# Performance work log

Hardware: AMD Instinct MI355X
Metric: run time of the kernel (lower is better)

## Reference

```python
"""Hybrid decoder trunk: 4 pre-RMSNorm residual layers followed by a final RMSNorm.

Even layers: sliding-window GQA with per-head attention sinks (mixer A) and native sparse
attention with compressed / selected / sliding branches (mixer B) run as parallel head groups
behind ONE combined input projection and ONE output projection (outputs concatenated over heads).
Odd layers: forgetting attention (FoX) over all heads.
Every layer: squared-ReLU MLP channel mixer. A and B logits carry a T5 relative-position bias
from one table shared by all layers; FoX heads use only their forget-gate decay.

Input  x: (BATCH, SEQ, D_MODEL) float32.  Output: (BATCH, SEQ, D_MODEL).
"""
import math
import jax, jax.numpy as jnp
from jax import lax
import numpy as np

D_MODEL = 2048
BATCH = 4
SEQ = 4096
DEPTH = 4

HEAD_DIM = 64
N_MIX_HEADS = D_MODEL // HEAD_DIM
A_Q_HEADS = N_MIX_HEADS // 2
A_KV_HEADS = A_Q_HEADS // 4
A_WINDOW = 128
B_Q_HEADS = N_MIX_HEADS - A_Q_HEADS
B_KV_HEADS = 2
NSA_CMP_LEN = 32
NSA_CMP_STRIDE = 16
NSA_CMP_HIDDEN = 4 * HEAD_DIM
NSA_SEL_LEN = 64
NSA_TOP_N = 16
NSA_WINDOW = 512
NSA_FORCE_SCORE = 1.0e4
C_HEADS = N_MIX_HEADS
D_FF = 4 * D_MODEL
REL_BUCKETS = 32
REL_MAX_DIST = 1024
REL_HEADS = A_Q_HEADS + B_Q_HEADS
Q_BLOCK = 128
RMS_EPS = 1e-6
ATTN_SCALE = HEAD_DIM ** -0.5
EVEN_SIZES = (A_Q_HEADS * HEAD_DIM, A_KV_HEADS * HEAD_DIM, A_KV_HEADS * HEAD_DIM, B_Q_HEADS * HEAD_DIM) + (B_KV_HEADS * HEAD_DIM,) * 6 + (3 * B_Q_HEADS,)
EVEN_IN = sum(EVEN_SIZES)
EVEN_MIX = (A_Q_HEADS + B_Q_HEADS) * HEAD_DIM
C_MIX = C_HEADS * HEAD_DIM
ODD_IN = 3 * C_MIX + C_HEADS


def rms_norm(x, g):
    xf = x.astype(jnp.float32)
    y = xf * lax.rsqrt(jnp.mean(xf * xf, axis=-1, keepdims=True) + RMS_EPS)
    return (y * g.astype(jnp.float32)).astype(x.dtype)


def rel_bucket(dist):
    n = jnp.maximum(dist, 0)
    max_exact = REL_BUCKETS // 2
    nf = jnp.maximum(n, 1).astype(jnp.float32)
    large = max_exact + (jnp.log(nf / max_exact) / math.log(REL_MAX_DIST / max_exact) * (REL_BUCKETS - max_exact)).astype(jnp.int32)
    return jnp.where(n < max_exact, n, jnp.minimum(large, REL_BUCKETS - 1))


def head_bias(tab, dist, g, r):
    b = tab[rel_bucket(dist)]
    return jnp.moveaxis(b, -1, 0).reshape(g, r, *dist.shape)


def masked_softmax(s, mask):
    s = jnp.where(mask, s.astype(jnp.float32), -jnp.inf)
    m = jnp.max(s, axis=-1, keepdims=True)
    m = jnp.where(jnp.isfinite(m), m, 0.0)
    e = jnp.exp(s - m)
    return e / jnp.maximum(jnp.sum(e, axis=-1, keepdims=True), 1e-30)


def sink_softmax(s, mask, sink):
    s = jnp.where(mask, s.astype(jnp.float32), -jnp.inf)
    m = jnp.maximum(jnp.max(s, axis=-1, keepdims=True), sink)
    e = jnp.exp(s - m)
    return e / (jnp.sum(e, axis=-1, keepdims=True) + jnp.exp(sink - m))


def swa_sink_attention(q, k, v, sinks, tab):
    B, T = q.shape[0], q.shape[1]
    G, R = A_KV_HEADS, A_Q_HEADS // A_KV_HEADS
    nb = T // Q_BLOCK
    n_prev = -(-A_WINDOW // Q_BLOCK)
    n_keys = (n_prev + 1) * Q_BLOCK

    def band(t):
        tp = jnp.pad(t, ((0, 0), (n_prev * Q_BLOCK, 0), (0, 0), (0, 0)))
        parts = [tp[:, j * Q_BLOCK:j * Q_BLOCK + T].reshape(B, nb, Q_BLOCK, G, HEAD_DIM) for j in range(n_prev + 1)]
        return jnp.concatenate(parts, axis=2)

    kb, vb = band(k), band(v)
    qb = q.reshape(B, nb, Q_BLOCK, G, R, HEAD_DIM)
    kk = jnp.arange(n_keys)
    dist = jnp.arange(Q_BLOCK)[:, None] + n_prev * Q_BLOCK - kk[None, :]
    kpos = jnp.arange(nb)[:, None] * Q_BLOCK - n_prev * Q_BLOCK + kk[None, :]
    mask = ((dist >= 0) & (dist < A_WINDOW))[None] & (kpos >= 0)[:, None, :]
    s = jnp.einsum('bnqgrd,bnkgd->bgrnqk', qb, kb) * ATTN_SCALE
    s = s.astype(jnp.float32) + head_bias(tab, dist, G, R)[:, :, None]
    p = sink_softmax(s, mask, sinks.astype(jnp.float32).reshape(G, R, 1, 1, 1))
    o = jnp.einsum('bgrnqk,bnkgd->bnqgrd', p.astype(v.dtype), vb)
    return o.reshape(B, T, A_Q_HEADS * HEAD_DIM)


def nsa_compress(kv, pe, w1, w2):
    T = kv.shape[1]
    n_cmp = (T - NSA_CMP_LEN) // NSA_CMP_STRIDE + 1
    idx = (jnp.arange(n_cmp) * NSA_CMP_STRIDE)[:, None] + jnp.arange(NSA_CMP_LEN)[None, :]
    blocks = kv[:, idx] + pe[None, None, :, None, :]
    hid = jax.nn.gelu(jnp.einsum('bnlgd,ldf->bngf', blocks, w1.reshape(NSA_CMP_LEN, HEAD_DIM, NSA_CMP_HIDDEN)))
    return jnp.einsum('bngf,fd->bngd', hid, w2)


def nsa_attention(q, k_c, v_c, k_s, v_s, k_w, v_w, gates, tab):
    B, T = q.shape[0], q.shape[1]
    G, R = B_KV_HEADS, B_Q_HEADS // B_KV_HEADS
    nb = T // Q_BLOCK
    NC = k_c.shape[1]
    NS = T // NSA_SEL_LEN
    top_n = min(NSA_TOP_N, NS)
    cstart = jnp.arange(NC) * NSA_CMP_STRIDE
    cend = cstart + NSA_CMP_LEN - 1
    sstart = jnp.arange(NS) * NSA_SEL_LEN
    overlap = ((cstart[:, None] < sstart[None, :] + NSA_SEL_LEN) & (cstart[:, None] + NSA_CMP_LEN > sstart[None, :])).astype(jnp.float32)
    tab_g = jnp.transpose(tab.reshape(REL_BUCKETS, G, R), (1, 0, 2))
    g_ids = jnp.arange(G)[None, :, None, None]
    ks_blk = jnp.transpose(k_s.reshape(B, NS, NSA_SEL_LEN, G, HEAD_DIM), (0, 3, 1, 2, 4))
    vs_blk = jnp.transpose(v_s.reshape(B, NS, NSA_SEL_LEN, G, HEAD_DIM), (0, 3, 1, 2, 4))
    kw_pad = jnp.pad(k_w, ((0, 0), (NSA_WINDOW, 0), (0, 0), (0, 0)))
    vw_pad = jnp.pad(v_w, ((0, 0), (NSA_WINDOW, 0), (0, 0), (0, 0)))
    take_blocks = jax.vmap(jax.vmap(lambda blk, ix: blk[ix]))
    q_blocks = jnp.transpose(q.reshape(B, nb, Q_BLOCK, G, R, HEAD_DIM), (1, 0, 2, 3, 4, 5))
    g_blocks = jnp.transpose(gates.reshape(B, nb, Q_BLOCK, G, R, 3), (1, 0, 2, 3, 4, 5))
    blk_ids = jnp.arange(NS)

    def one_block(args):
        i, qb, gb = args
        qpos = i * Q_BLOCK + jnp.arange(Q_BLOCK)
        dc = qpos[:, None] - cend[None, :]
        s_c = jnp.einsum('bqgrd,bcgd->bgrqc', qb, k_c) * ATTN_SCALE
        p_c = masked_softmax(s_c.astype(jnp.float32) + head_bias(tab, dc, G, R), dc >= 0)
        o_c = jnp.einsum('bgrqc,bcgd->bqgrd', p_c.astype(v_c.dtype), v_c)
        imp = jnp.einsum('bgrqc,cs->bgqs', p_c, overlap)
        cur = qpos // NSA_SEL_LEN
        forced = (blk_ids[None, :] == 0) | (blk_ids[None, :] == cur[:, None]) | (blk_ids[None, :] == cur[:, None] - 1)
        future = sstart[None, :] > qpos[:, None]
        imp = jnp.where(future, -jnp.inf, jnp.where(forced, NSA_FORCE_SCORE, imp))
        top_val, top_idx = lax.top_k(imp, top_n)
        n_sel = top_n * NSA_SEL_LEN
        ks = take_blocks(ks_blk, top_idx).reshape(B, G, Q_BLOCK, n_sel, HEAD_DIM)
        vs = take_blocks(vs_blk, top_idx).reshape(B, G, Q_BLOCK, n_sel, HEAD_DIM)
        kpos_s = (top_idx[..., None] * NSA_SEL_LEN + jnp.arange(NSA_SEL_LEN)).reshape(B, G, Q_BLOCK, n_sel)
        ds = qpos[None, None, :, None] - kpos_s
        mask_s = jnp.repeat(jnp.isfinite(top_val), NSA_SEL_LEN, axis=-1) & (ds >= 0)
        bias_s = jnp.moveaxis(tab_g[g_ids, rel_bucket(ds)], -1, 2)
        s_s = jnp.einsum('bqgrd,bgqkd->bgrqk', qb, ks) * ATTN_SCALE
        p_s = masked_softmax(s_s.astype(jnp.float32) + bias_s, mask_s[:, :, None])
        o_s = jnp.einsum('bgrqk,bgqkd->bqgrd', p_s.astype(vs.dtype), vs)
        kw = lax.dynamic_slice_in_dim(kw_pad, i * Q_BLOCK, Q_BLOCK + NSA_WINDOW, axis=1)
        vw = lax.dynamic_slice_in_dim(vw_pad, i * Q_BLOCK, Q_BLOCK + NSA_WINDOW, axis=1)
        kpos_w = i * Q_BLOCK - NSA_WINDOW + jnp.arange(Q_BLOCK + NSA_WINDOW)
        dw = qpos[:, None] - kpos_w[None, :]
        mask_w = (dw >= 0) & (dw < NSA_WINDOW) & (kpos_w >= 0)[None, :]
        s_w = jnp.einsum('bqgrd,bkgd->bgrqk', qb, kw) * ATTN_SCALE
        p_w = masked_softmax(s_w.astype(jnp.float32) + head_bias(tab, dw, G, R), mask_w)
        o_w = jnp.einsum('bgrqk,bkgd->bqgrd', p_w.astype(vw.dtype), vw)
        g = jax.nn.sigmoid(gb.astype(jnp.float32)).astype(qb.dtype)
        o = g[..., 0:1] * o_c + g[..., 1:2] * o_s + g[..., 2:3] * o_w
        return o.reshape(B, Q_BLOCK, B_Q_HEADS * HEAD_DIM)

    out = lax.map(one_block, (jnp.arange(nb), q_blocks, g_blocks))
    return jnp.transpose(out, (1, 0, 2, 3)).reshape(B, T, B_Q_HEADS * HEAD_DIM)


def forgetting_attention(q, k, v, f_logit):
    B, T, H = q.shape[0], q.shape[1], q.shape[2]
    nb = T // Q_BLOCK
    c = jnp.moveaxis(jnp.cumsum(jax.nn.log_sigmoid(f_logit.astype(jnp.float32)), axis=1), 1, 2)
    q_blocks = jnp.transpose(q.reshape(B, nb, Q_BLOCK, H, HEAD_DIM), (1, 0, 2, 3, 4))
    c_blocks = jnp.transpose(c.reshape(B, H, nb, Q_BLOCK), (2, 0, 1, 3))
    kpos = jnp.arange(T)

    def one_block(args):
        i, qb, cq = args
        qpos = i * Q_BLOCK + jnp.arange(Q_BLOCK)
        s = jnp.einsum('bqhd,bkhd->bhqk', qb, k).astype(jnp.float32) * ATTN_SCALE
        s = s + cq[..., None] - c[:, :, None, :]
        p = masked_softmax(s, kpos[None, :] <= qpos[:, None])
        return jnp.einsum('bhqk,bkhd->bqhd', p.astype(v.dtype), v)

    out = lax.map(one_block, (jnp.arange(nb), q_blocks, c_blocks))
    return jnp.transpose(out, (1, 0, 2, 3, 4)).reshape(B, T, H * HEAD_DIM)


def even_mixer(h, w_in, w_out, sinks, pe_k, pe_v, ck_w1, ck_w2, cv_w1, cv_w2, rel_bias):
    B, T = h.shape[0], h.shape[1]
    splits = [int(s) for s in np.cumsum(EVEN_SIZES)[:-1]]
    qa, ka, va, qb, kc, vc, ksl, vsl, kwn, vwn, gt = jnp.split(h @ w_in, splits, axis=-1)
    heads = lambda t, n: t.reshape(B, T, n, HEAD_DIM)
    a_out = swa_sink_attention(heads(qa, A_Q_HEADS), heads(ka, A_KV_HEADS), heads(va, A_KV_HEADS), sinks, rel_bias[:, :A_Q_HEADS])
    k_cmp = nsa_compress(heads(kc, B_KV_HEADS), pe_k, ck_w1, ck_w2)
    v_cmp = nsa_compress(heads(vc, B_KV_HEADS), pe_v, cv_w1, cv_w2)
    b_out = nsa_attention(heads(qb, B_Q_HEADS), k_cmp, v_cmp, heads(ksl, B_KV_HEADS), heads(vsl, B_KV_HEADS), heads(kwn, B_KV_HEADS), heads(vwn, B_KV_HEADS), gt, rel_bias[:, A_Q_HEADS:])
    return jnp.concatenate([a_out, b_out], axis=-1) @ w_out


def odd_mixer(h, w_in, w_out, f_bias):
    B, T = h.shape[0], h.shape[1]
    q, k, v, f = jnp.split(h @ w_in, [C_MIX, 2 * C_MIX, 3 * C_MIX], axis=-1)
    heads = lambda t: t.reshape(B, T, C_HEADS, HEAD_DIM)
    return forgetting_attention(heads(q), heads(k), heads(v), f + f_bias) @ w_out


def setup_inputs(seed: int = 0) -> dict:
    key = jax.random.key(seed)
    ks = jax.random.split(key, 20)
    ne = (DEPTH + 1) // 2
    no = DEPTH // 2
    nrm = lambda k, shape, scale: jax.random.normal(k, shape, jnp.float32) * scale
    flat_cmp = NSA_CMP_LEN * HEAD_DIM
    return {
        'x': nrm(ks[0], (BATCH, SEQ, D_MODEL), 1.0),
        'rel_bias': nrm(ks[1], (REL_BUCKETS, REL_HEADS), 0.3),
        'norm_mix': 1.0 + nrm(ks[2], (DEPTH, D_MODEL), 0.05),
        'norm_ffn': 1.0 + nrm(ks[3], (DEPTH, D_MODEL), 0.05),
        'norm_final': 1.0 + nrm(ks[4], (D_MODEL,), 0.05),
        'w_in_even': nrm(ks[5], (ne, D_MODEL, EVEN_IN), D_MODEL ** -0.5),
        'w_out_even': nrm(ks[6], (ne, EVEN_MIX, D_MODEL), EVEN_MIX ** -0.5),
        'a_sinks': nrm(ks[7], (ne, A_Q_HEADS), 0.5),
        'nsa_pe_k': nrm(ks[8], (ne, NSA_CMP_LEN, HEAD_DIM), 0.1),
        'nsa_pe_v': nrm(ks[9], (ne, NSA_CMP_LEN, HEAD_DIM), 0.1),
        'nsa_cmp_k_w1': nrm(ks[10], (ne, flat_cmp, NSA_CMP_HIDDEN), flat_cmp ** -0.5),
        'nsa_cmp_k_w2': nrm(ks[11], (ne, NSA_CMP_HIDDEN, HEAD_DIM), NSA_CMP_HIDDEN ** -0.5),
        'nsa_cmp_v_w1': nrm(ks[12], (ne, flat_cmp, NSA_CMP_HIDDEN), flat_cmp ** -0.5),
        'nsa_cmp_v_w2': nrm(ks[13], (ne, NSA_CMP_HIDDEN, HEAD_DIM), NSA_CMP_HIDDEN ** -0.5),
        'w_in_odd': nrm(ks[14], (no, D_MODEL, ODD_IN), D_MODEL ** -0.5),
        'w_out_odd': nrm(ks[15], (no, C_MIX, D_MODEL), C_MIX ** -0.5),
        'fox_fgate_b': 3.0 + nrm(ks[16], (no, C_HEADS), 0.5),
        'w_ffn_up': nrm(ks[17], (DEPTH, D_MODEL, D_FF), D_MODEL ** -0.5),
        'w_ffn_down': nrm(ks[18], (DEPTH, D_FF, D_MODEL), D_FF ** -0.5),
    }


def reference(x, rel_bias, norm_mix, norm_ffn, norm_final, w_in_even, w_out_even, a_sinks, nsa_pe_k, nsa_pe_v, nsa_cmp_k_w1, nsa_cmp_k_w2, nsa_cmp_v_w1, nsa_cmp_v_w2, w_in_odd, w_out_odd, fox_fgate_b, w_ffn_up, w_ffn_down):
    for layer in range(DEPTH):
        h = rms_norm(x, norm_mix[layer])
        if layer % 2 == 0:
            e = layer // 2
            x = x + even_mixer(h, w_in_even[e], w_out_even[e], a_sinks[e], nsa_pe_k[e], nsa_pe_v[e], nsa_cmp_k_w1[e], nsa_cmp_k_w2[e], nsa_cmp_v_w1[e], nsa_cmp_v_w2[e], rel_bias)
        else:
            o = layer // 2
            x = x + odd_mixer(h, w_in_odd[o], w_out_odd[o], fox_fgate_b[o])
        h = rms_norm(x, norm_ffn[layer])
        u = jax.nn.relu(h @ w_ffn_up[layer])
        x = x + (u * u) @ w_ffn_down[layer]
    return rms_norm(x, norm_final)
```

## Files before the change

### kernel.hip

```cpp
#include <hip/hip_runtime.h>
#include <hip/hip_cooperative_groups.h>
#include <cstdio>
#include <cstdint>
#include <cmath>
namespace cg = cooperative_groups;
__device__ __forceinline__ int mk_ltid() { int t = threadIdx.x; asm volatile("" : "+v"(t)); return t; }
__device__ __forceinline__ int mk_bid() { int t = blockIdx.x; asm volatile("" : "+s"(t)); return t; }
__device__ __forceinline__ int mk_grid() { int t = gridDim.x; asm volatile("" : "+s"(t)); return t; }
namespace pg8 {
#define PG8_LAS __attribute__((address_space(3)))
typedef unsigned short bf16_t;
typedef short bf16x8 __attribute__((ext_vector_type(8)));
typedef float f32x4 __attribute__((ext_vector_type(4)));
typedef unsigned u32x4 __attribute__((ext_vector_type(4)));
constexpr int BM = 256, BK = 64, HALF = 128, HTB = HALF * BK * 2  , STAGE_BYTES = 8 * HTB, NXCD = 8, WGM = 8;

__host__ __device__ __forceinline__ int lds_byte(int r, int c) { const int st = (r >> 4) * 2 + (c >> 5), rr = r & 15, cc = c & 31, ob = rr * 64 + cc * 2; return st * 1024 + (ob ^ (((ob >> 9) & 1) << 5)); }
__host__ __device__ __forceinline__ void stage_rc(int b, int& R, int& C) { const int st = b / 1024, sb = b % 1024, swz = sb ^ (((sb >> 9) & 1) << 5); R = (st >> 1) * 16 + swz / 64; C = (st & 1) * 32 + (swz % 64) / 2; }
__host__ __device__ __forceinline__ int perm32(int rho) { const int n = rho >> 4, i = rho & 15; return 8 * (i >> 2) + 4 * n + (i & 3); }

struct Unit { int pm, pn; };
struct Gemm { const bf16_t* A; const bf16_t* Bt; int M, N, K; };

struct StaticOrder {
    int nM, nN, nwg, G, c;
    __host__ __device__ void init(int M, int N, int G_, int c_) { nM = M / BM; nN = N / BM; nwg = nM * nN; G = G_; c = c_; }
    __host__ __device__ bool next(int i, Unit& u) const {
        const long L = (long)i * G + c; if (L >= nwg) return false;
        int wgid = (int)L; { const int q = nwg / NXCD, r = nwg % NXCD, xcd = wgid % NXCD, off = wgid / NXCD; wgid = (xcd < r ? xcd * (q + 1) : r * (q + 1) + (xcd - r) * q) + off; }
        const int nig = WGM * nN, gid = wgid / nig, fm = gid * WGM, gsz = (nM - fm) < WGM ? (nM - fm) : WGM;
        u.pm = fm + ((wgid % nig) % gsz); u.pn = (wgid % nig) / gsz; return true;
    }
    __device__ __forceinline__ void a_ready(const Unit&) const {}
    __device__ __forceinline__ void done(const Unit&) const {}
};

__device__ __forceinline__ unsigned cvt_pk_bf16(float lo, float hi) { unsigned r; asm volatile("v_cvt_pk_bf16_f32 %0, %1, %2" : "=v"(r) : "v"(lo), "v"(hi)); return r; }
typedef float f32x2 __attribute__((ext_vector_type(2)));
template <int ACT  > struct EpiBf16 {
    static constexpr bool PERM = true, AFTER_DRAIN = false;
    bf16_t* O; int ldc;
    __device__ __forceinline__ void operator()(const f32x4 (&acc)[2][2][4][2], const Unit& u, int wr, int wc, int fr, int fq) const {
        const int row0 = u.pm * BM + wr * 64 + fr; const int col0 = u.pn * BM + wc * 32 + 8 * fq;
#pragma unroll
        for (int ai = 0; ai < 2; ++ai)
#pragma unroll
            for (int m = 0; m < 4; ++m) { bf16_t* rowp = O + (size_t)(row0 + ai * HALF + m * 16) * ldc + col0;
#pragma unroll
                for (int bj = 0; bj < 2; ++bj) { f32x4 v0 = acc[ai][bj][m][0], v1 = acc[ai][bj][m][1];
                    if (ACT == 2) {
#pragma unroll
                        for (int e = 0; e < 4; ++e) { float a = v0[e] > 0.f ? v0[e] : 0.f; v0[e] = a * a; float b = v1[e] > 0.f ? v1[e] : 0.f; v1[e] = b * b; } }
                    u32x4 w; w.x = cvt_pk_bf16(v0[0], v0[1]); w.y = cvt_pk_bf16(v0[2], v0[3]); w.z = cvt_pk_bf16(v1[0], v1[1]); w.w = cvt_pk_bf16(v1[2], v1[3]);
                    *(u32x4*)(rowp + bj * HALF) = w; } }
    }
};
struct EpiRes {
    static constexpr bool PERM = false, AFTER_DRAIN = false;
    const float* base; float* out; int ldc;
    __device__ __forceinline__ void operator()(const f32x4 (&acc)[2][2][4][2], const Unit& u, int wr, int wc, int fr, int fq) const {
        const int row0 = u.pm * BM + wr * 64 + fr; const int col0 = u.pn * BM + wc * 32 + 4 * fq;
#pragma unroll
        for (int ai = 0; ai < 2; ++ai)
#pragma unroll
            for (int m = 0; m < 4; ++m) { const size_t off = (size_t)(row0 + ai * HALF + m * 16) * ldc + col0;
#pragma unroll
                for (int bj = 0; bj < 2; ++bj)
#pragma unroll
                    for (int n = 0; n < 2; ++n) { const f32x4 b = *(const f32x4*)(base + off + bj * HALF + n * 16); *(f32x4*)(out + off + bj * HALF + n * 16) = b + acc[ai][bj][m][n]; } }
    }
};
template <class Epi, class Sched, bool ALIGN_EPI = false, bool SP2 = false>
__device__ __forceinline__ void gemm_phase(PG8_LAS unsigned char* lds, const Gemm g, const Sched& S, const Epi& E) {
    const int tid = mk_ltid(), wid = __builtin_amdgcn_readfirstlane(tid >> 6), lane = tid & 63, wr = wid >> 2, wc = wid & 3, fr = lane & 15, fq = lane >> 4;
    const int K = g.K, nt = K / BK;
    unsigned voffA[2], voffB[2];
#pragma unroll
    for (int i = 0; i < 2; ++i) { int R, C; stage_rc(tid * 16 + i * 8192, R, C); const int Rb = Epi::PERM ? ((R & ~31) + perm32(R & 31)) : R;
        voffA[i] = (unsigned)(R * K + C) * 2u; voffB[i] = (unsigned)(Rb * K + C) * 2u; }
    const size_t kstep = (size_t)(BK * 2);
    const size_t hstep = (size_t)HALF * K * 2;
    const size_t tstep = 2 * hstep;
    const unsigned ldsw = (unsigned)wid * 1024u;
    const int aoff = lds_byte(wr * 64 + fr, fq * 8), boff = lds_byte(wc * 32 + fr, fq * 8);
#define PG8_SA(b, h) (((b) * 2 + (h)) * HTB)
#define PG8_SB(b, h) ((4 + (b) * 2 + (h)) * HTB)
#define PG8_STAGE(bufoff, gbase, voff) do { _Pragma("unroll") for (int _i = 0; _i < 2; ++_i) \
        __builtin_amdgcn_global_load_lds((const unsigned*)((const char*)(gbase) + (voff)[_i]), (PG8_LAS unsigned*)(lds + (bufoff) + ldsw + _i * 8192), 16, 0, 0); } while (0)
#define PG8_LDA(dst, b, h) do { _Pragma("unroll") for (int m = 0; m < 4; ++m) _Pragma("unroll") for (int k = 0; k < 2; ++k) dst[m][k] = *(const PG8_LAS bf16x8*)(lds + PG8_SA(b, h) + aoff + m * 2048 + k * 1024); } while (0)
#define PG8_LDB(dst, b, h) do { _Pragma("unroll") for (int n = 0; n < 2; ++n) _Pragma("unroll") for (int k = 0; k < 2; ++k) dst[n][k] = *(const PG8_LAS bf16x8*)(lds + PG8_SB(b, h) + boff + n * 2048 + k * 1024); } while (0)
#define PG8_MMA(ai, bj, At, Bt) do { __builtin_amdgcn_s_setprio(1); _Pragma("unroll") for (int m = 0; m < 4; ++m) _Pragma("unroll") for (int n = 0; n < 2; ++n) _Pragma("unroll") for (int k = 0; k < 2; ++k) \
        acc[ai][bj][m][n] = __builtin_amdgcn_mfma_f32_16x16x32_bf16(Bt[n][k], At[m][k], acc[ai][bj][m][n], 0, 0, 0); __builtin_amdgcn_s_setprio(0); } while (0)
#define PG8_WAIT_V(n) asm volatile("s_waitcnt vmcnt(" #n ")" ::: "memory")
#define PG8_WAIT_L(n) asm volatile("s_waitcnt lgkmcnt(" #n ")" ::: "memory")
#define PG8_BAR __builtin_amdgcn_s_barrier()
#define PG8_SCHED __builtin_amdgcn_sched_barrier(0)
    Unit cur, nxt; int ui = 0;
    if (!S.next(0, cur)) return;
    f32x4 acc[2][2][4][2];
#pragma unroll
    for (int a = 0; a < 2; ++a)
#pragma unroll
        for (int b = 0; b < 2; ++b)
#pragma unroll
            for (int m = 0; m < 4; ++m)
#pragma unroll
                for (int n = 0; n < 2; ++n) acc[a][b][m][n] = (f32x4){0.f, 0.f, 0.f, 0.f};
    bf16x8 At[4][2], B0[2][2], B1[2][2];
    const char* cA = (const char*)g.A + (size_t)cur.pm * tstep; const char* cB = (const char*)g.Bt + (size_t)cur.pn * tstep;
    S.a_ready(cur);
    if constexpr (SP2) {
        PG8_STAGE(PG8_SB(0, 0), cB, voffB); PG8_STAGE(PG8_SB(0, 1), cB + hstep, voffB); PG8_STAGE(PG8_SA(0, 0), cA, voffA); PG8_STAGE(PG8_SA(0, 1), cA + hstep, voffA);
        if (wr == 1) PG8_BAR;
        PG8_WAIT_V(2); PG8_BAR;
        PG8_STAGE(PG8_SB(1, 0), cB + kstep, voffB); PG8_STAGE(PG8_SA(1, 0), cA + kstep, voffA); PG8_STAGE(PG8_SB(1, 1), cB + hstep + kstep, voffB);
        PG8_WAIT_V(6); PG8_BAR;
    } else {
        PG8_STAGE(PG8_SB(0, 0), cB, voffB); PG8_STAGE(PG8_SA(0, 0), cA, voffA); PG8_STAGE(PG8_SB(0, 1), cB + hstep, voffB); PG8_STAGE(PG8_SA(0, 1), cA + hstep, voffA);
        if (wr == 1) PG8_BAR;
        PG8_WAIT_V(4); PG8_BAR;
        PG8_STAGE(PG8_SB(1, 0), cB + kstep, voffB); PG8_STAGE(PG8_SA(1, 0), cA + kstep, voffA); PG8_STAGE(PG8_SB(1, 1), cB + hstep + kstep, voffB);
        PG8_WAIT_V(6); PG8_BAR;
    }
    for (;;) {
        const bool has_next = S.next(ui + 1, nxt);
        const char* nA = has_next ? (const char*)g.A + (size_t)nxt.pm * tstep : cA; const char* nB = has_next ? (const char*)g.Bt + (size_t)nxt.pn * tstep : cB;
        for (int t = 0; t < nt; t += 2) {
            const bool last = (t == nt - 2);
            const char* a1 = cA + (size_t)(t + 1) * kstep;
            const char* a2 = last ? nA : cA + (size_t)(t + 2) * kstep; const char* b2 = last ? nB : cB + (size_t)(t + 2) * kstep;
            const char* a3 = a2 + kstep; const char* b3 = b2 + kstep;
            if (last && has_next) S.a_ready(nxt);
            if constexpr (SP2) {
            PG8_LDB(B0, 0, 0); PG8_LDB(B1, 0, 1); PG8_SCHED; PG8_LDA(At, 0, 0); PG8_STAGE(PG8_SA(1, 1), a1 + hstep, voffA);
            PG8_WAIT_V(8); PG8_WAIT_L(0); PG8_BAR; PG8_MMA(0, 0, At, B0); PG8_MMA(0, 1, At, B1); PG8_BAR; PG8_SCHED;
            PG8_LDA(At, 0, 1); PG8_STAGE(PG8_SB(0, 0), b2, voffB); PG8_STAGE(PG8_SB(0, 1), b2 + hstep, voffB); PG8_STAGE(PG8_SA(0, 0), a2, voffA);
            PG8_WAIT_V(8); PG8_WAIT_L(0); PG8_BAR; PG8_MMA(1, 0, At, B0); PG8_MMA(1, 1, At, B1); PG8_BAR; PG8_SCHED;
            PG8_LDB(B0, 1, 0); PG8_LDB(B1, 1, 1); PG8_SCHED; PG8_LDA(At, 1, 0); PG8_STAGE(PG8_SA(0, 1), a2 + hstep, voffA);
            PG8_WAIT_V(8); PG8_WAIT_L(0); PG8_BAR; PG8_MMA(0, 0, At, B0); PG8_MMA(0, 1, At, B1); PG8_BAR; PG8_SCHED;
            PG8_LDA(At, 1, 1); PG8_STAGE(PG8_SB(1, 0), b3, voffB); PG8_STAGE(PG8_SB(1, 1), b3 + hstep, voffB); PG8_STAGE(PG8_SA(1, 0), a3, voffA);
            PG8_WAIT_V(8); PG8_WAIT_L(0); PG8_BAR; PG8_MMA(1, 0, At, B0); PG8_MMA(1, 1, At, B1); PG8_BAR; PG8_SCHED;
            } else {
            PG8_LDB(B0, 0, 0); PG8_SCHED; PG8_LDA(At, 0, 0); PG8_STAGE(PG8_SA(1, 1), a1 + hstep, voffA);
            PG8_WAIT_L(8); PG8_BAR; PG8_WAIT_L(0); PG8_MMA(0, 0, At, B0); PG8_BAR; PG8_SCHED;
            PG8_LDB(B1, 0, 1); PG8_STAGE(PG8_SB(0, 0), b2, voffB);
            PG8_BAR; PG8_WAIT_L(0); PG8_MMA(0, 1, At, B1); PG8_BAR;
            PG8_LDA(At, 0, 1); PG8_STAGE(PG8_SA(0, 0), a2, voffA);
            PG8_BAR; PG8_WAIT_L(0); PG8_MMA(1, 0, At, B0); PG8_BAR; PG8_SCHED;
            PG8_STAGE(PG8_SB(0, 1), b2 + hstep, voffB);
            PG8_WAIT_V(6); PG8_BAR; PG8_MMA(1, 1, At, B1); PG8_BAR;
            PG8_LDB(B0, 1, 0); PG8_SCHED; PG8_LDA(At, 1, 0); PG8_STAGE(PG8_SA(0, 1), a2 + hstep, voffA);
            PG8_WAIT_L(8); PG8_BAR; PG8_WAIT_L(0); PG8_MMA(0, 0, At, B0); PG8_BAR; PG8_SCHED;
            PG8_LDB(B1, 1, 1); PG8_STAGE(PG8_SB(1, 0), b3, voffB);
            PG8_BAR; PG8_WAIT_L(0); PG8_MMA(0, 1, At, B1); PG8_BAR;
            PG8_LDA(At, 1, 1); PG8_STAGE(PG8_SA(1, 0), a3, voffA);
            PG8_BAR; PG8_WAIT_L(0); PG8_MMA(1, 0, At, B0); PG8_BAR; PG8_SCHED;
            PG8_STAGE(PG8_SB(1, 1), b3 + hstep, voffB);
            PG8_WAIT_V(6); PG8_BAR; PG8_MMA(1, 1, At, B1); PG8_BAR;
            }
        }
        if constexpr (ALIGN_EPI) { if (wr == 0) PG8_BAR; }
        if constexpr (!Epi::AFTER_DRAIN) { E(acc, cur, wr, wc, fr, fq); S.done(cur); }
        if (!has_next) break;
#pragma unroll
        for (int a = 0; a < 2; ++a)
#pragma unroll
            for (int b = 0; b < 2; ++b)
#pragma unroll
                for (int m = 0; m < 4; ++m)
#pragma unroll
                    for (int n = 0; n < 2; ++n) acc[a][b][m][n] = (f32x4){0.f, 0.f, 0.f, 0.f};
        cur = nxt; cA = nA; cB = nB; ++ui;
        if constexpr (ALIGN_EPI) { if (wr == 1) PG8_BAR; }
    }
    PG8_WAIT_V(0);
    if constexpr (!ALIGN_EPI) { if (wr == 0) PG8_BAR; }
    PG8_BAR;
    if constexpr (Epi::AFTER_DRAIN) { E.fused(acc, cur, wr, wc, fr, fq, lds, wid, lane); S.done(cur); }
#undef PG8_SA
#undef PG8_SB
#undef PG8_STAGE
#undef PG8_LDA
#undef PG8_LDB
#undef PG8_MMA
#undef PG8_WAIT_V
#undef PG8_WAIT_L
#undef PG8_BAR
#undef PG8_SCHED
}
}

#define LAS __attribute__((address_space(3)))
typedef unsigned short bf16_t;
typedef short v8s __attribute__((ext_vector_type(8)));
typedef short v4s __attribute__((ext_vector_type(4)));
typedef float v4f __attribute__((ext_vector_type(4)));
typedef float v16f __attribute__((ext_vector_type(16)));
typedef unsigned v4u __attribute__((ext_vector_type(4)));
typedef unsigned v2u __attribute__((ext_vector_type(2)));

constexpr int DM = 2048, NB = 4, SEQ = 4096, MTOK = NB * SEQ, DFF = 8192;
constexpr int EVEN_IN = 3376, EVEN_PAD = 3584, ODD_IN = 6176, ODD_PAD = 6400;
constexpr int E_QA = 0, E_KA = 1024, E_VA = 1280, E_QB = 1536, E_KC = 2560, E_VC = 2688, E_KS = 2816, E_VS = 2944, E_KW = 3072, E_VW = 3200, E_GT = 3328;
constexpr int O_Q = 0, O_K = 2048, O_V = 4096, O_F = 6144;
constexpr float LOG2E = 1.4426950408889634f;
constexpr float C1 = 0.125f * LOG2E;
constexpr float RMS_EPS = 1e-6f;

constexpr size_t MiB = 1u << 20;
constexpr size_t WS_WUP = 16 * MiB, WS_WDN = 144 * MiB, WS_WIE = 272 * MiB, WS_WIO = 300 * MiB, WS_WOE = 350 * MiB, WS_WOO = 366 * MiB;
constexpr size_t WS_CW1 = 382 * MiB, WS_CW2 = 386 * MiB, WS_KCMP = 387 * MiB, WS_VCMP = 387 * MiB + 512 * 1024, WS_C = 388 * MiB;
constexpr size_t WS_XN = 392 * MiB, WS_QKV = 456 * MiB, WS_AO = 656 * MiB, WS_H = 456 * MiB, WS_END = 720 * MiB;

constexpr int KP = 144, VP = 144, TILEB = 64 * 144;
constexpr int LDS_BYTES = 160 * 1024;

struct Args { const float* in[19]; float* out; unsigned char* ws; };
__device__ __forceinline__ const unsigned char __attribute__((address_space(4)))* karg_base() {
    const unsigned char __attribute__((address_space(4)))* kp = (const unsigned char __attribute__((address_space(4)))*)__builtin_amdgcn_kernarg_segment_ptr();
    asm volatile("" : "+s"(kp)); return kp; }
__device__ __forceinline__ const float* arg_in(int i) { return *(const float* const __attribute__((address_space(4)))*)(karg_base() + 8 * i); }
__device__ __forceinline__ float* arg_out() { return *(float* const __attribute__((address_space(4)))*)(karg_base() + 8 * 19); }
__device__ __forceinline__ unsigned char* arg_ws() { return *(unsigned char* const __attribute__((address_space(4)))*)(karg_base() + 8 * 20); }

__device__ __forceinline__ unsigned pkbf(float lo, float hi) {
    typedef float f2 __attribute__((ext_vector_type(2))); typedef __bf16 b2 __attribute__((ext_vector_type(2)));
    f2 v = {lo, hi}; b2 b = __builtin_convertvector(v, b2); return __builtin_bit_cast(unsigned, b);
}
__device__ __forceinline__ float bf2f(unsigned short u) { return __uint_as_float(((unsigned)u) << 16); }
__device__ __forceinline__ float ex2(float x) { return __builtin_amdgcn_exp2f(x); }
__device__ __forceinline__ void lds_add(LAS unsigned* p, unsigned v) { (void)__hip_atomic_fetch_add(p, v, __ATOMIC_RELAXED, __HIP_MEMORY_SCOPE_WORKGROUP); }
__device__ __forceinline__ void lds_or(LAS unsigned* p, unsigned v) { (void)__hip_atomic_fetch_or(p, v, __ATOMIC_RELAXED, __HIP_MEMORY_SCOPE_WORKGROUP); }
__device__ __forceinline__ int crow(int r, int hi) { return (r & 3) + 8 * (r >> 2) + 4 * hi; }
__device__ __forceinline__ v16f mfma32(v8s a, v8s b, v16f c) { return __builtin_amdgcn_mfma_f32_32x32x16_bf16(a, b, c, 0, 0, 0); }
__device__ __forceinline__ float wave_sum(float v) {
#pragma unroll
    for (int o = 1; o < 64; o <<= 1) v += __shfl_xor(v, o);
    return v;
}

__device__ __forceinline__ void tr_load(float (&v)[32], const float* W, int K, int N, int item, int lane) {
    const int nblk = (N + 31) / 32, kb = item / nblk, nb = item - kb * nblk, k0 = 64 * kb, n0 = 32 * nb;
    const int nn = n0 + (lane & 31); const bool ok = nn < N;
    const float* p = W + (size_t)(k0 + (lane >> 5)) * N + (ok ? nn : 0);
#pragma unroll
    for (int i = 0; i < 32; ++i) { const float x = p[(size_t)(2 * i) * N]; v[i] = ok ? x : 0.f; }
}
__device__ __forceinline__ void tr_put(const float (&v)[32], LAS float* scr, int lane) {
#pragma unroll
    for (int i = 0; i < 32; ++i) scr[(2 * i + (lane >> 5)) * 33 + (lane & 31)] = v[i];
}
__device__ __forceinline__ void tr_store(bf16_t* WT, int K, int N, LAS float* scr, int item, int lane) {
    const int nblk = (N + 31) / 32, kb = item / nblk, nb = item - kb * nblk, k0 = 64 * kb, n0 = 32 * nb;
    const int c = lane & 7;
#pragma unroll
    for (int j = 0; j < 4; ++j) { const int n = (lane >> 3) + 8 * j; const LAS float* s = scr + (8 * c) * 33 + n;
        v4u o; o.x = pkbf(s[0 * 33], s[1 * 33]); o.y = pkbf(s[2 * 33], s[3 * 33]); o.z = pkbf(s[4 * 33], s[5 * 33]); o.w = pkbf(s[6 * 33], s[7 * 33]);
        *(v4u*)(WT + (size_t)(n0 + n) * K + k0 + 8 * c) = o; }
}

__device__ __forceinline__ void prologue_phase(LAS unsigned char* lds) {
    const int tid = mk_ltid(), lane = tid & 63, wave = __builtin_amdgcn_readfirstlane(tid >> 6);
    LAS float* scr = (LAS float*)(lds + wave * 16384);
    const int gw = mk_bid() * 8 + wave, NGW = mk_grid() * 8;
    for (int mi = 0; mi < 24; ++mi) {
        unsigned char* ws = arg_ws();
        const float* W; int K, N; bf16_t* WT;
        if (mi < 4) { W = arg_in(17) + (size_t)mi * DM * DFF; K = DM; N = DFF; WT = (bf16_t*)(ws + WS_WUP) + (size_t)mi * DFF * DM; }
        else if (mi < 8) { const int L = mi - 4; W = arg_in(18) + (size_t)L * DFF * DM; K = DFF; N = DM; WT = (bf16_t*)(ws + WS_WDN) + (size_t)L * DM * DFF; }
        else if (mi < 10) { const int e = mi - 8; W = arg_in(5) + (size_t)e * DM * EVEN_IN; K = DM; N = EVEN_IN; WT = (bf16_t*)(ws + WS_WIE) + (size_t)e * EVEN_PAD * DM; }
        else if (mi < 12) { const int e = mi - 10; W = arg_in(14) + (size_t)e * DM * ODD_IN; K = DM; N = ODD_IN; WT = (bf16_t*)(ws + WS_WIO) + (size_t)e * ODD_PAD * DM; }
        else if (mi < 14) { const int e = mi - 12; W = arg_in(6) + (size_t)e * DM * DM; K = DM; N = DM; WT = (bf16_t*)(ws + WS_WOE) + (size_t)e * DM * DM; }
        else if (mi < 16) { const int e = mi - 14; W = arg_in(15) + (size_t)e * DM * DM; K = DM; N = DM; WT = (bf16_t*)(ws + WS_WOO) + (size_t)e * DM * DM; }
        else if (mi < 20) { const int e = (mi - 16) & 1, kv = (mi - 16) >> 1; W = arg_in(kv ? 12 : 10) + (size_t)e * 2048 * 256; K = 2048; N = 256; WT = (bf16_t*)(ws + WS_CW1) + (size_t)(e * 2 + kv) * 256 * 2048; }
        else { const int e = (mi - 20) & 1, kv = (mi - 20) >> 1; W = arg_in(kv ? 13 : 11) + (size_t)e * 256 * 64; K = 256; N = 64; WT = (bf16_t*)(ws + WS_CW2) + (size_t)(e * 2 + kv) * 64 * 256; }
        const int nitems = (K / 64) * ((N + 31) / 32);
        float v[32];
        int it = gw;
        if (it < nitems) tr_load(v, W, K, N, it, lane);
        while (it < nitems) {
            tr_put(v, scr, lane);
            const int nx = it + NGW;
            if (nx < nitems) tr_load(v, W, K, N, nx, lane);
            asm volatile("s_waitcnt lgkmcnt(0)" ::: "memory");
            tr_store(WT, K, N, scr, it, lane);
            asm volatile("s_waitcnt lgkmcnt(0)" ::: "memory");
            it = nx;
        }
    }
}

__device__ __forceinline__ void norm_phase(const float* X, const float* g, bf16_t* XN, float* OUTF) {
    const int tid = mk_ltid(), lane = tid & 63, wave = tid >> 6;
    const int gw = mk_bid() * 8 + wave, NGW = mk_grid() * 8;
    v4f gv[8];
#pragma unroll
    for (int j = 0; j < 8; ++j) gv[j] = *((const v4f*)g + lane + 64 * j);
    for (int m = gw; m < MTOK; m += NGW) {
        const v4f* xr = (const v4f*)(X + (size_t)m * DM) + lane;
        v4f v[8]; float s = 0.f;
#pragma unroll
        for (int j = 0; j < 8; ++j) { v[j] = xr[64 * j]; s += (v[j].x * v[j].x + v[j].y * v[j].y) + (v[j].z * v[j].z + v[j].w * v[j].w); }
        const float r = 1.0f / sqrtf(wave_sum(s) * (1.f / DM) + RMS_EPS);
        if (OUTF) {
            v4f* o = (v4f*)(OUTF + (size_t)m * DM) + lane;
#pragma unroll
            for (int j = 0; j < 8; ++j) o[64 * j] = v[j] * r * gv[j];
        } else {
            v2u* o = (v2u*)(XN + (size_t)m * DM) + lane;
#pragma unroll
            for (int j = 0; j < 8; ++j) { const v4f y = v[j] * r * gv[j]; v2u w; w.x = pkbf(y.x, y.y); w.y = pkbf(y.z, y.w); o[64 * j] = w; }
        }
    }
}

constexpr int KTB = 64 * KP, VHB = 4096 + 64, VTB = 2 * VHB;
constexpr int ATT_K = 0, ATT_V = 3 * KTB, ATT_AUX = ATT_V + 3 * VTB, ATT_END = ATT_AUX + 3 * 64 * 4 + 128;
static_assert(ATT_END == 53504, "attention LDS map");

__device__ __forceinline__ void qk_tile(const LAS unsigned char* Kt, const v8s (&qf)[4], v16f& p0, v16f& p1, int r32, int hi) {
    const LAS unsigned char* kb = Kt + r32 * KP + hi * 16;
    v16f z;
#pragma unroll
    for (int r = 0; r < 16; ++r) z[r] = 0.f;
    p0 = z; p1 = z;
#pragma unroll
    for (int s = 0; s < 4; ++s) {
        const v8s a0 = *(const LAS v8s*)(kb + s * 32);
        const v8s a1 = *(const LAS v8s*)(kb + 32 * KP + s * 32);
        p0 = mfma32(a0, qf[s], p0); p1 = mfma32(a1, qf[s], p1);
    }
}
__device__ __forceinline__ v4s trrd(const LAS unsigned char* p) { return __builtin_bit_cast(v4s, __builtin_amdgcn_ds_read_tr16_b64_v4i16((LAS v4s*)p)); }
__device__ __forceinline__ void pv_tile(const LAS unsigned char* Vt, const v16f& p0, const v16f& p1, v16f (&oT)[2], int lane) {
    const int hi = lane >> 5;
    v4u w[4];
    w[0] = (v4u){pkbf(p0[0], p0[1]), pkbf(p0[2], p0[3]), pkbf(p0[4], p0[5]), pkbf(p0[6], p0[7])};
    w[1] = (v4u){pkbf(p0[8], p0[9]), pkbf(p0[10], p0[11]), pkbf(p0[12], p0[13]), pkbf(p0[14], p0[15])};
    w[2] = (v4u){pkbf(p1[0], p1[1]), pkbf(p1[2], p1[3]), pkbf(p1[4], p1[5]), pkbf(p1[6], p1[7])};
    w[3] = (v4u){pkbf(p1[8], p1[9]), pkbf(p1[10], p1[11]), pkbf(p1[12], p1[13]), pkbf(p1[14], p1[15])};
    const LAS unsigned char* vb = Vt + (4 * hi + ((lane & 15) >> 2)) * 64 + (16 * ((lane >> 4) & 1) + 4 * (lane & 3)) * 2;
#pragma unroll
    for (int dt = 0; dt < 2; ++dt)
#pragma unroll
        for (int ks = 0; ks < 4; ++ks) {
            const int kvb = 16 * (ks & 1) + 32 * (ks >> 1);
            const v4s lo = trrd(vb + dt * VHB + kvb * 64), h4 = trrd(vb + dt * VHB + (kvb + 8) * 64);
            const v8s af = (v8s){lo[0], lo[1], lo[2], lo[3], h4[0], h4[1], h4[2], h4[3]};
            oT[dt] = mfma32(af, __builtin_bit_cast(v8s, w[ks]), oT[dt]);
        }
}
__device__ __forceinline__ float max3f(float a, float b, float c) { return __builtin_fmaxf(__builtin_fmaxf(a, b), c); }
__device__ __forceinline__ void softmax_step(v16f& p0, v16f& p1, v16f (&oT)[2], float& m, float& l, bool rowok) {
    float a = max3f(p0[0], p0[1], p1[0]), b = max3f(p0[2], p0[3], p1[1]); a = max3f(a, p1[2], p1[3]);
#pragma unroll
    for (int r = 4; r < 16; r += 4) { a = max3f(a, p0[r], p0[r + 1]); b = max3f(b, p0[r + 2], p0[r + 3]); a = max3f(a, p1[r], p1[r + 1]); b = max3f(b, p1[r + 2], p1[r + 3]); }
    float mx = fmaxf(a, b);
    mx = fmaxf(mx, __shfl_xor(mx, 32));
    if (!rowok) mx = -INFINITY;
    const float mn = fmaxf(m, mx);
    const float mu = (mn == -INFINITY) ? 0.f : mn;
    if (__any(mn > m)) {
        const float alpha = ex2(m - mu);
        oT[0] = oT[0] * alpha; oT[1] = oT[1] * alpha; l *= alpha;
    }
    const float mue = rowok ? mu : INFINITY;
    p0 = p0 - mue; p1 = p1 - mue;
#pragma unroll
    for (int r = 0; r < 16; ++r) { p0[r] = ex2(p0[r]); p1[r] = ex2(p1[r]); }
    const v16f s = p0 + p1;
    l += ((s[0] + s[1]) + (s[2] + s[3])) + ((s[4] + s[5]) + (s[6] + s[7])) + (((s[8] + s[9]) + (s[10] + s[11])) + ((s[12] + s[13]) + (s[14] + s[15])));
    m = mn;
}
__device__ __forceinline__ v4u ld_tile(const bf16_t* base, int row0, int pitch, int tid) { return *(const v4u*)(base + (size_t)(row0 + (tid >> 3)) * pitch + (tid & 7) * 8); }
__device__ __forceinline__ void st_k(LAS unsigned char* T, v4u v, int tid) { *(LAS v4u*)(T + (tid >> 3) * KP + (tid & 7) * 16) = v; }
__device__ __forceinline__ void st_v(LAS unsigned char* T, v4u v, int tid) { *(LAS v4u*)(T + ((tid >> 2) & 1) * VHB + (tid >> 3) * 64 + (tid & 3) * 16) = v; }
__device__ __forceinline__ void store_o(bf16_t* Orow, const v16f (&o)[2], int hi) {
#pragma unroll
    for (int dt = 0; dt < 2; ++dt)
#pragma unroll
        for (int g = 0; g < 4; ++g) { v2u w; w.x = pkbf(o[dt][4 * g], o[dt][4 * g + 1]); w.y = pkbf(o[dt][4 * g + 2], o[dt][4 * g + 3]);
            *(v2u*)(Orow + dt * 32 + 8 * g + 4 * hi) = w; }
}
__device__ __forceinline__ int rel_bucket(int n) {
    if (n < 16) return n;
    const float v = __log2f((float)n * (1.f / 16.f)) * (16.f / 6.f) + 1e-5f;
    const int b = 16 + (int)v; return b < 31 ? b : 31;
}

template <bool AUX, class Seq, class Sc>
__device__ __forceinline__ void attn_engine(LAS unsigned char* lds, const bf16_t* Kg, const bf16_t* Vg, int pitch, const float* auxg, Seq seq, const v8s (&qf)[4],
                                            v16f (&oT)[2], float& m, float& l, const Sc& sc, int tid, int lane) {
    const int r32 = lane & 31, hi = lane >> 5;
    int tc = seq.pop(); if (tc < 0) return;
    int tn = seq.pop(), tnn = (tn >= 0) ? seq.pop() : -1;
    LAS float* AUXL = (LAS float*)(lds + ATT_AUX);
    v4u kr = ld_tile(Kg, 64 * tc, pitch, tid), vr = ld_tile(Vg, 64 * tc, pitch, tid); float ar = 0.f;
    if (AUX && tid < 64) ar = auxg[64 * tc + tid];
    v4u kr2 = kr, vr2 = vr; float ar2 = 0.f;
    if (tn >= 0) { kr2 = ld_tile(Kg, 64 * tn, pitch, tid); vr2 = ld_tile(Vg, 64 * tn, pitch, tid); if (AUX && tid < 64) ar2 = auxg[64 * tn + tid]; }
    __syncthreads();
    st_k(lds + ATT_K, kr, tid); st_v(lds + ATT_V, vr, tid); if (AUX && tid < 64) AUXL[tid] = ar;
    if (tn >= 0) { st_k(lds + ATT_K + KTB, kr2, tid); st_v(lds + ATT_V + VTB, vr2, tid); if (AUX && tid < 64) AUXL[64 + tid] = ar2; }
    if (tnn >= 0) { kr = ld_tile(Kg, 64 * tnn, pitch, tid); vr = ld_tile(Vg, 64 * tnn, pitch, tid); if (AUX && tid < 64) ar = auxg[64 * tnn + tid]; }
    __syncthreads();
    v16f a0, a1, b0, b1;
    int bi = 0;
    if (sc.active(tc)) { qk_tile(lds + ATT_K, qf, a0, a1, r32, hi); sc.apply(a0, a1, tc, AUXL); }
#define ATT_STEP(C0, C1, N0, N1) { \
        __syncthreads(); \
        const int b2_ = (bi >= 1) ? bi - 1 : 2, b1_ = (bi == 2) ? 0 : bi + 1; int t3_ = -1; \
        if (tnn >= 0) { st_k(lds + ATT_K + b2_ * KTB, kr, tid); st_v(lds + ATT_V + b2_ * VTB, vr, tid); if (AUX && tid < 64) AUXL[b2_ * 64 + tid] = ar; \
            t3_ = seq.pop(); \
            if (t3_ >= 0) { kr = ld_tile(Kg, 64 * t3_, pitch, tid); vr = ld_tile(Vg, 64 * t3_, pitch, tid); if (AUX && tid < 64) ar = auxg[64 * t3_ + tid]; } } \
        const bool actn_ = (tn >= 0) && sc.active(tn); \
        if (actn_) qk_tile(lds + ATT_K + b1_ * KTB, qf, N0, N1, r32, hi); \
        __builtin_amdgcn_sched_barrier(0); \
        if (sc.active(tc)) { softmax_step(C0, C1, oT, m, l, sc.rowok(tc)); pv_tile(lds + ATT_V + bi * VTB, C0, C1, oT, lane); } \
        if (actn_) sc.apply(N0, N1, tn, AUXL + b1_ * 64); \
        tc = tn; tn = tnn; tnn = t3_; bi = b1_; \
        if (tc < 0) break; }
    for (;;) {
        ATT_STEP(a0, a1, b0, b1)
        ATT_STEP(b0, b1, a0, a1)
    }
#undef ATT_STEP
}
struct RangeSeq { int cur, last; __device__ __forceinline__ int pop() { const int t = cur; if (t > last) return -1; cur = t + 1; return t; } };
struct MaskSeq { unsigned long long rem; __device__ __forceinline__ int pop() { if (rem == 0ull) return -1; const int t = __builtin_ctzll(rem); rem &= rem - 1ull; return t; } };

__device__ __forceinline__ void cumsum_phase(LAS unsigned char* lds, const bf16_t* QKV, const float* fb, float* CL2) {
    const int tid = mk_ltid(), lane = tid & 63, wave = tid >> 6;
    LAS float* wtot = (LAS float*)lds;
    for (int u = mk_bid(); u < NB * 32; u += mk_grid()) {
        const int b = u >> 5, h = u & 31; const float bias = fb[h];
        float v[8]; float run = 0.f;
#pragma unroll
        for (int i = 0; i < 8; ++i) { const int t = tid * 8 + i; const float x = bf2f(QKV[(size_t)(b * SEQ + t) * ODD_PAD + O_F + h]) + bias;
            const float ls = fminf(x, 0.f) - log1pf(expf(-fabsf(x))); run += ls; v[i] = run; }
        float inc = run;
#pragma unroll
        for (int o = 1; o < 64; o <<= 1) { const float t = __shfl_up(inc, o); if (lane >= o) inc += t; }
        __syncthreads();
        if (lane == 63) wtot[wave] = inc;
        __syncthreads();
        float off = inc - run;
        for (int w2 = 0; w2 < wave; ++w2) off += wtot[w2];
        float* o = CL2 + (size_t)u * SEQ + tid * 8;
#pragma unroll
        for (int i = 0; i < 8; ++i) o[i] = (v[i] + off) * LOG2E;
    }
}

struct FoxSc {
    int qw0, qpos, hi;
    __device__ __forceinline__ bool active(int t) const { return 64 * t <= qw0 + 31; }
    __device__ __forceinline__ bool rowok(int) const { return true; }
    __device__ __forceinline__ void apply(v16f& p0, v16f& p1, int t, const LAS float* aux) const {
        const LAS float* kbp = aux + 4 * hi;
        v16f c0, c1;
#pragma unroll
        for (int g = 0; g < 4; ++g) {
            const v4f x0 = *(const LAS v4f*)(kbp + 8 * g), x1 = *(const LAS v4f*)(kbp + 32 + 8 * g);
#pragma unroll
            for (int e = 0; e < 4; ++e) { c0[4 * g + e] = x0[e]; c1[4 * g + e] = x1[e]; }
        }
        p0 = p0 * C1 - c0; p1 = p1 * C1 - c1;
        if (64 * t + 63 > qw0) {
#pragma unroll
            for (int r = 0; r < 16; ++r) { const int kv = 64 * t + crow(r, hi);
                if (kv > qpos) p0[r] = -INFINITY; if (kv + 32 > qpos) p1[r] = -INFINITY; }
        }
    }
};

__device__ __forceinline__ void fox_phase(LAS unsigned char* lds, const bf16_t* QKV, const float* CL2, bf16_t* AO) {
    const int w = __builtin_amdgcn_readfirstlane(mk_ltid() >> 6);
    for (int j = mk_bid(); j < NB * 32 * 16; j += mk_grid()) {
        const int tid = mk_ltid(), lane = tid & 63, r32 = lane & 31, hi = lane >> 5;
        const int rr = j >> 7, bh = j & 127, i2 = rr >> 1; int sel = rr & 1; if (i2 & 1) sel ^= 1;
        const int qb = 15 - (2 * i2 + sel), b = bh >> 5, h = bh & 31;
        const int q0 = qb * 256, qw0 = q0 + 32 * w, qpos = qw0 + r32;
        const bf16_t* Qg = QKV + (size_t)(b * SEQ + qpos) * ODD_PAD + O_Q + h * 64 + hi * 8;
        v8s qf[4];
#pragma unroll
        for (int s = 0; s < 4; ++s) qf[s] = *(const v8s*)(Qg + s * 16);
        const bf16_t* Kg = QKV + (size_t)(b * SEQ) * ODD_PAD + O_K + h * 64;
        const bf16_t* Vg = QKV + (size_t)(b * SEQ) * ODD_PAD + O_V + h * 64;
        v16f oT[2];
#pragma unroll
        for (int r = 0; r < 16; ++r) { oT[0][r] = 0.f; oT[1][r] = 0.f; }
        float m = -INFINITY, l = 0.f;
        const FoxSc sc{qw0, qpos, hi};
        attn_engine<true>(lds, Kg, Vg, ODD_PAD, CL2 + (size_t)(b * 32 + h) * SEQ, RangeSeq{0, (q0 + 256) / 64 - 1}, qf, oT, m, l, sc, tid, lane);
        l += __shfl_xor(l, 32);
        const float inv = 1.f / l;
        oT[0] = oT[0] * inv; oT[1] = oT[1] * inv;
        store_o(AO + (size_t)(b * SEQ + qpos) * DM + h * 64, oT, hi);
    }
}

__device__ __forceinline__ float gelu_tanh(float x) {
    const float u = 0.7978845608028654f * (x + 0.044715f * x * x * x);
    const float t = 1.f - 2.f / (1.f + __expf(2.f * u));
    return 0.5f * x * (1.f + t);
}
__device__ __forceinline__ void compress_unit(LAS unsigned char* lds, int u, const bf16_t* QKV, const float* pe_k, const float* pe_v,
                                              const bf16_t* CW1  , const bf16_t* CW2  , bf16_t* KCMP, bf16_t* VCMP) {
    const int tid = mk_ltid(), lane = tid & 63, w = __builtin_amdgcn_readfirstlane(tid >> 6), r32 = lane & 31, hi = lane >> 5;
    const int kv = u >> 6, b = (u >> 4) & 3, g = (u >> 3) & 1, ch = u & 7;
    const float* pe = kv ? pe_v : pe_k;
    const bf16_t* W1 = CW1 + (size_t)kv * 256 * 2048; const bf16_t* W2 = CW2 + (size_t)kv * 64 * 256;
    bf16_t* OUT = (kv ? VCMP : KCMP) + (size_t)((b * 2 + g) * 256 + ch * 32) * 64;
    const int n = ch * 32 + r32;
    const bf16_t* Ag = QKV + (size_t)(b * SEQ + 16 * n) * EVEN_PAD + (kv ? E_VC : E_KC) + g * 64 + hi * 8;
    const bf16_t* Bg = W1 + (size_t)(32 * w + r32) * 2048 + hi * 8;
    LAS bf16_t* HID = (LAS bf16_t*)lds;
    LAS float* PE = (LAS float*)(lds + 20480);
    v16f acc;
#pragma unroll
    for (int r = 0; r < 16; ++r) acc[r] = 0.f;
    __syncthreads();
    *(LAS v4f*)(PE + tid * 4) = *(const v4f*)(pe + tid * 4);
    __syncthreads();
#pragma unroll 8
    for (int st = 0; st < 128; ++st) {
        const int li = st >> 2, d0 = (st & 3) * 16;
        const v4u ar = *(const v4u*)(Ag + (size_t)li * EVEN_PAD + d0);
        const v4f pa = *(const LAS v4f*)(PE + li * 64 + d0 + hi * 8), pb = *(const LAS v4f*)(PE + li * 64 + d0 + hi * 8 + 4);
        const v8s bfr = *(const v8s*)(Bg + st * 16);
        v4u aw;
        aw.x = pkbf(__uint_as_float(ar.x << 16) + pa.x, __uint_as_float(ar.x & 0xffff0000u) + pa.y);
        aw.y = pkbf(__uint_as_float(ar.y << 16) + pa.z, __uint_as_float(ar.y & 0xffff0000u) + pa.w);
        aw.z = pkbf(__uint_as_float(ar.z << 16) + pb.x, __uint_as_float(ar.z & 0xffff0000u) + pb.y);
        aw.w = pkbf(__uint_as_float(ar.w << 16) + pb.z, __uint_as_float(ar.w & 0xffff0000u) + pb.w);
        acc = mfma32(__builtin_bit_cast(v8s, aw), bfr, acc);
    }
#pragma unroll
    for (int r = 0; r < 16; ++r) HID[crow(r, hi) * 264 + 32 * w + r32] = (bf16_t)(pkbf(gelu_tanh(acc[r]), 0.f) & 0xffffu);
    __syncthreads();
    if (w < 2) {
        v16f o;
#pragma unroll
        for (int r = 0; r < 16; ++r) o[r] = 0.f;
        const bf16_t* B2 = W2 + (size_t)(32 * w + r32) * 256 + hi * 8;
#pragma unroll
        for (int st = 0; st < 16; ++st) {
            const v8s af = *(const LAS v8s*)(HID + r32 * 264 + st * 16 + hi * 8);
            const v8s bfr = *(const v8s*)(B2 + st * 16);
            o = mfma32(af, bfr, o);
        }
#pragma unroll
        for (int r = 0; r < 16; ++r) { const int nl = crow(r, hi); const bool valid = (ch * 32 + nl) < 255;
            OUT[(size_t)nl * 64 + 32 * w + r32] = valid ? (bf16_t)(pkbf(o[r], 0.f) & 0xffffu) : (bf16_t)0; }
    }
}

template <int NEGPAD>
struct TabSc {
    const LAS float* tb;
    int qpos, hi;
    __device__ __forceinline__ void apply_tab(v16f& p0, v16f& p1, int t) const {
        const LAS float* bp = tb + (NEGPAD + qpos - 64 * t - 63 - 4 * hi);
        v16f c0, c1;
#pragma unroll
        for (int r = 0; r < 16; ++r) { c0[r] = bp[63 - ((r & 3) + 8 * (r >> 2))]; c1[r] = bp[31 - ((r & 3) + 8 * (r >> 2))]; }
        p0 = p0 * C1 + c0; p1 = p1 * C1 + c1;
    }
};
struct SwaSc : TabSc<64> {
    int qw0;
    __device__ __forceinline__ bool active(int t) const { return 64 * t + 63 >= qw0 - 127 && 64 * t <= qw0 + 31; }
    __device__ __forceinline__ bool rowok(int) const { return true; }
    __device__ __forceinline__ void apply(v16f& p0, v16f& p1, int t, const LAS float*) const { apply_tab(p0, p1, t); }
};

__device__ __forceinline__ void swa_unit(LAS unsigned char* lds, int u, const bf16_t* QKV, const float* relb, const float* sinks, bf16_t* AO) {
    const int tid = mk_ltid(), lane = tid & 63, w = __builtin_amdgcn_readfirstlane(tid >> 6), r32 = lane & 31, hi = lane >> 5;
    LAS float* TB = (LAS float*)(lds + ATT_END);
    const int qblk = u >> 4, b = (u >> 2) & 3, g = u & 3;
    const int hq = 4 * g + (w >> 1), q0 = 64 * qblk, qw0 = q0 + 32 * (w & 1), qpos = qw0 + r32;
    __syncthreads();
    for (int i = tid; i < 1024; i += 512) { const int hh = i >> 8, d = (i & 255) - 64; TB[i] = (d >= 0 && d < 128) ? relb[rel_bucket(d) * 32 + 4 * g + hh] * LOG2E : -INFINITY; }
    const bf16_t* Qg = QKV + (size_t)(b * SEQ + qpos) * EVEN_PAD + E_QA + hq * 64 + hi * 8;
    v8s qf[4];
#pragma unroll
    for (int s = 0; s < 4; ++s) qf[s] = *(const v8s*)(Qg + s * 16);
    const bf16_t* Kg = QKV + (size_t)(b * SEQ) * EVEN_PAD + E_KA + g * 64;
    const bf16_t* Vg = QKV + (size_t)(b * SEQ) * EVEN_PAD + E_VA + g * 64;
    v16f oT[2];
#pragma unroll
    for (int r = 0; r < 16; ++r) { oT[0][r] = 0.f; oT[1][r] = 0.f; }
    float m = -INFINITY, l = 0.f;
    SwaSc sc; sc.tb = TB + (w >> 1) * 256; sc.qpos = qpos; sc.hi = hi; sc.qw0 = qw0;
    attn_engine<false>(lds, Kg, Vg, EVEN_PAD, nullptr, RangeSeq{(qblk >= 2) ? qblk - 2 : 0, qblk}, qf, oT, m, l, sc, tid, lane);
    l += __shfl_xor(l, 32);
    const float sk = sinks[hq] * LOG2E;
    const float mf = fmaxf(m, sk);
    const float a = ex2(m - mf);
    const float inv = a / (l * a + ex2(sk - mf));
    oT[0] = oT[0] * inv; oT[1] = oT[1] * inv;
    store_o(AO + (size_t)(b * SEQ + qpos) * DM + hq * 64, oT, hi);
}

__device__ __forceinline__ void evenA_phase(LAS unsigned char* lds, const bf16_t* QKV, const float* relb, const float* sinks, const float* pe_k, const float* pe_v,
                                            const bf16_t* CW1, const bf16_t* CW2, bf16_t* KCMP, bf16_t* VCMP, bf16_t* AO) {
    for (int u = mk_bid(); u < 128 + 1024; u += mk_grid()) {
        if (u < 128) compress_unit(lds, u, QKV, pe_k, pe_v, CW1, CW2, KCMP, VCMP);
        else swa_unit(lds, u - 128, QKV, relb, sinks, AO);
    }
}

constexpr int NSA_TS = 1184, NSA_TW = 704;
constexpr int NSA_OFF_TS = ATT_END, NSA_OFF_TW = NSA_OFF_TS + 8 * NSA_TS * 4, NSA_OFF_IMP = NSA_OFF_TW + 8 * NSA_TW * 4, NSA_OFF_SEL = NSA_OFF_IMP + 32 * 64 * 4, NSA_OFF_UNI = NSA_OFF_SEL + 32 * 8;
static_assert(NSA_OFF_UNI + 64 <= LDS_BYTES, "NSA LDS map");

struct NsaSelSc : TabSc<64> {
    int q0; unsigned mlo, mhi;
    __device__ __forceinline__ bool active(int) const { return true; }
    __device__ __forceinline__ bool rowok(int t) const { return ((t < 32 ? (mlo >> t) : (mhi >> (t - 32))) & 1u) != 0u; }
    __device__ __forceinline__ void apply(v16f& p0, v16f& p1, int t, const LAS float*) const {
        if (q0 - (64 * t + 63) >= 1024) { const float b31 = tb[64 + 1024]; p0 = p0 * C1 + b31; p1 = p1 * C1 + b31; }
        else apply_tab(p0, p1, t);
    }
};
struct NsaWinSc : TabSc<64> {
    __device__ __forceinline__ bool active(int) const { return true; }
    __device__ __forceinline__ bool rowok(int) const { return true; }
    __device__ __forceinline__ void apply(v16f& p0, v16f& p1, int t, const LAS float*) const { apply_tab(p0, p1, t); }
};

__device__ __forceinline__ void nsa_phase(LAS unsigned char* lds, const bf16_t* QKV, const float* relb, const bf16_t* KCMP, const bf16_t* VCMP, bf16_t* AO) {
    const int w = __builtin_amdgcn_readfirstlane(mk_ltid() >> 6);
    LAS unsigned char* KT = lds + ATT_K; LAS unsigned char* VT = lds + ATT_V;
    LAS float* TS = (LAS float*)(lds + NSA_OFF_TS); LAS float* TW = (LAS float*)(lds + NSA_OFF_TW); LAS unsigned* IMP = (LAS unsigned*)(lds + NSA_OFF_IMP);
    LAS unsigned* SEL = (LAS unsigned*)(lds + NSA_OFF_SEL); LAS unsigned* UNI = (LAS unsigned*)(lds + NSA_OFF_UNI);
    int cur_g = -1;
#define NSA_GATE(i) (1.f / (1.f + __expf(-bf2f(QKV[(size_t)(b * SEQ + qpos) * EVEN_PAD + E_GT + hq * 3 + (i)]))))
    for (int u = mk_bid(); u < 1024; u += mk_grid()) {
        const int qblk = 127 - (u >> 3), b = (u >> 1) & 3, g = u & 1;
        const int hq = 8 * g + w, q0 = 32 * qblk, bg = b * 2 + g;
        v8s qf[4]; v16f ot[2], oT[2];
        {
            const int tid = mk_ltid(), lane = tid & 63, r32 = lane & 31, hi = lane >> 5, qpos = q0 + r32;
            __syncthreads();
            if (g != cur_g) { cur_g = g;
                for (int i = tid; i < 8 * NSA_TS; i += 512) { const int hh = i / NSA_TS, d = i - hh * NSA_TS - 64;
                    TS[i] = (d >= 0) ? relb[rel_bucket(d < 1024 ? d : 1024) * 32 + 16 + 8 * g + hh] * LOG2E : -INFINITY; }
                for (int i = tid; i < 8 * NSA_TW; i += 512) { const int hh = i / NSA_TW, d = i - hh * NSA_TW - 64;
                    TW[i] = (d >= 0 && d < 512) ? relb[rel_bucket(d) * 32 + 16 + 8 * g + hh] * LOG2E : -INFINITY; } }
            for (int i = tid; i < 32 * 64; i += 512) IMP[i] = 0u;
            if (tid < 2) UNI[tid] = 0u;
            const bf16_t* Qrow = QKV + (size_t)(b * SEQ + qpos) * EVEN_PAD;
#pragma unroll
            for (int s = 0; s < 4; ++s) qf[s] = *(const v8s*)(Qrow + E_QB + hq * 64 + hi * 8 + s * 16);
#pragma unroll
            for (int r = 0; r < 16; ++r) { ot[0][r] = 0.f; ot[1][r] = 0.f; }
        }
        const bf16_t* Kc = KCMP + (size_t)bg * 256 * 64; const bf16_t* Vc = VCMP + (size_t)bg * 256 * 64;
        const int nct = (2 * qblk) / 64 + 1;
        float m = -INFINITY, l = 0.f;
        {
            const int tid = mk_ltid(), lane = tid & 63, r32 = lane & 31, hi = lane >> 5, qpos = q0 + r32; const LAS float* tb = TS + w * NSA_TS + 64;
            v4u kr = ld_tile(Kc, 0, 64, tid);
            for (int t = 0; t < nct; ++t) {
                const int buf = t & 1;
                st_k(KT + buf * KTB, kr, tid);
                __syncthreads();
                if (t + 1 < nct) kr = ld_tile(Kc, 64 * (t + 1), 64, tid);
                v16f p0, p1;
                qk_tile(KT + buf * KTB, qf, p0, p1, r32, hi);
                float mx = -INFINITY;
#pragma unroll
                for (int r = 0; r < 16; ++r) {
                    const int c0 = 64 * t + crow(r, hi); const int d0 = qpos - 16 * c0 - 31, d1 = d0 - 512;
                    p0[r] = p0[r] * C1 + tb[min(max(d0, -1), 1024)]; p1[r] = p1[r] * C1 + tb[min(max(d1, -1), 1024)];
                    mx = fmaxf(mx, fmaxf(p0[r], p1[r]));
                }
                mx = fmaxf(mx, __shfl_xor(mx, 32));
                const float mn = fmaxf(m, mx), mu = (mn == -INFINITY) ? 0.f : mn;
                float rs = 0.f;
#pragma unroll
                for (int r = 0; r < 16; ++r) rs += ex2(p0[r] - mu) + ex2(p1[r] - mu);
                l = l * ex2(m - mu) + rs; m = mn;
            }
        }
        l += __shfl_xor(l, 32);
        {
            const int tid = mk_ltid(), lane = tid & 63, r32 = lane & 31, hi = lane >> 5, qpos = q0 + r32; const LAS float* tb = TS + w * NSA_TS + 64;
            const float mu = (m == -INFINITY) ? 0.f : m, il = (l > 0.f) ? 1.f / l : 0.f;
            const float gt0 = NSA_GATE(0);
            __syncthreads();
            v4u kr = ld_tile(Kc, 0, 64, tid), vr = ld_tile(Vc, 0, 64, tid);
            for (int t = 0; t < nct; ++t) {
                const int buf = t & 1;
                st_k(KT + buf * KTB, kr, tid); st_v(VT + buf * VTB, vr, tid);
                __syncthreads();
                if (t + 1 < nct) { kr = ld_tile(Kc, 64 * (t + 1), 64, tid); vr = ld_tile(Vc, 64 * (t + 1), 64, tid); }
                v16f p0, p1;
                qk_tile(KT + buf * KTB, qf, p0, p1, r32, hi);
#pragma unroll
                for (int r = 0; r < 16; ++r) {
                    const int c0 = 64 * t + crow(r, hi); const int d0 = qpos - 16 * c0 - 31, d1 = d0 - 512;
                    p0[r] = ex2(p0[r] * C1 + tb[min(max(d0, -1), 1024)] - mu) * il; p1[r] = ex2(p1[r] * C1 + tb[min(max(d1, -1), 1024)] - mu) * il;
                }
#pragma unroll
                for (int gq = 0; gq < 4; ++gq) {
                    const int sb0 = 16 * t + 2 * gq + hi, sb1 = sb0 + 8;
                    const unsigned a0 = (unsigned)(((p0[4 * gq] + p0[4 * gq + 1]) + (p0[4 * gq + 2] + p0[4 * gq + 3])) * 4194304.f + 0.5f);
                    const unsigned a1 = (unsigned)(((p1[4 * gq] + p1[4 * gq + 1]) + (p1[4 * gq + 2] + p1[4 * gq + 3])) * 4194304.f + 0.5f);
                    const unsigned e0 = (unsigned)(p0[4 * gq + 3] * 4194304.f + 0.5f), e1 = (unsigned)(p1[4 * gq + 3] * 4194304.f + 0.5f);
                    lds_add(IMP + r32 * 64 + sb0, a0); lds_add(IMP + r32 * 64 + sb1, a1);
                    lds_add(IMP + r32 * 64 + sb0 + 1, e0); if (sb1 + 1 < 64) lds_add(IMP + r32 * 64 + sb1 + 1, e1);
                }
                p0 = p0 * gt0; p1 = p1 * gt0;
                pv_tile(VT + buf * VTB, p0, p1, ot, lane);
            }
        }
        __syncthreads();
#pragma unroll 1
        for (int i = 0; i < 4; ++i) {
            const int lane = mk_ltid() & 63;
            const int qi = 4 * w + i, qp = q0 + qi, cur = qp >> 6;
            const unsigned v = IMP[qi * 64 + lane];
            const bool fut = lane > cur, forced = (lane == 0) || (lane == cur) || (lane == cur - 1);
            const unsigned key = ((fut ? 0u : (forced ? 0x3ffffffu : min(v + 1u, 0x3fffffeu))) << 6) | (unsigned)(63 - lane);
            int cnt = 0;
#pragma unroll
            for (int jj = 0; jj < 64; ++jj) { const unsigned kj = (unsigned)__builtin_amdgcn_readlane((int)key, jj); cnt += (kj > key) ? 1 : 0; }
            const unsigned long long msk = __ballot(!fut && cnt < 16);
            if (lane == 0) { SEL[2 * qi] = (unsigned)msk; SEL[2 * qi + 1] = (unsigned)(msk >> 32); lds_or(UNI, (unsigned)msk); lds_or(UNI + 1, (unsigned)(msk >> 32)); }
        }
        __syncthreads();
        {
            const int tid = mk_ltid(), lane = tid & 63, r32 = lane & 31, hi = lane >> 5, qpos = q0 + r32;
            const unsigned long long uni = ((unsigned long long)(unsigned)__builtin_amdgcn_readfirstlane((int)UNI[1]) << 32) | (unsigned)__builtin_amdgcn_readfirstlane((int)UNI[0]);
            const bf16_t* Kg = QKV + (size_t)(b * SEQ) * EVEN_PAD + E_KS + g * 64; const bf16_t* Vg = QKV + (size_t)(b * SEQ) * EVEN_PAD + E_VS + g * 64;
#pragma unroll
            for (int r = 0; r < 16; ++r) { oT[0][r] = 0.f; oT[1][r] = 0.f; }
            m = -INFINITY; l = 0.f;
            NsaSelSc sc; sc.tb = TS + w * NSA_TS; sc.qpos = qpos; sc.hi = hi; sc.q0 = q0; sc.mlo = SEL[2 * r32]; sc.mhi = SEL[2 * r32 + 1];
            attn_engine<false>(lds, Kg, Vg, EVEN_PAD, nullptr, MaskSeq{uni}, qf, oT, m, l, sc, tid, lane);
            l += __shfl_xor(l, 32);
            const float scl = (l > 0.f) ? NSA_GATE(1) / l : 0.f;
            ot[0] = ot[0] + oT[0] * scl; ot[1] = ot[1] + oT[1] * scl;
        }
        {
            const int tid = mk_ltid(), lane = tid & 63, r32 = lane & 31, hi = lane >> 5, qpos = q0 + r32;
            const bf16_t* Kg = QKV + (size_t)(b * SEQ) * EVEN_PAD + E_KW + g * 64; const bf16_t* Vg = QKV + (size_t)(b * SEQ) * EVEN_PAD + E_VW + g * 64;
#pragma unroll
            for (int r = 0; r < 16; ++r) { oT[0][r] = 0.f; oT[1][r] = 0.f; }
            m = -INFINITY; l = 0.f;
            NsaWinSc sc; sc.tb = TW + w * NSA_TW; sc.qpos = qpos; sc.hi = hi;
            attn_engine<false>(lds, Kg, Vg, EVEN_PAD, nullptr, RangeSeq{(q0 >= 511) ? ((q0 - 511) >> 6) : 0, (q0 + 31) >> 6}, qf, oT, m, l, sc, tid, lane);
            l += __shfl_xor(l, 32);
            const float scl = (l > 0.f) ? NSA_GATE(2) / l : 0.f;
            ot[0] = ot[0] + oT[0] * scl; ot[1] = ot[1] + oT[1] * scl;
            store_o(AO + (size_t)(b * SEQ + qpos) * DM + 1024 + hq * 64, ot, hi);
        }
    }
}

__global__ void __launch_bounds__(512, 2) fwd_mega(Args a_unused) {
    extern __shared__ __attribute__((aligned(16))) unsigned char lds_raw[];
    LAS unsigned char* lds = (LAS unsigned char*)lds_raw;
    cg::grid_group grid = cg::this_grid();
#define WSP(off) (arg_ws() + (off))
    prologue_phase(lds);
#ifdef DUP_PRO
    prologue_phase(lds);
#endif
    norm_phase(arg_in(0), arg_in(2), (bf16_t*)WSP(WS_XN), nullptr);
    grid.sync();
#pragma unroll 1
    for (int L = 0; L < 4; ++L) {
        const int e = L >> 1;
        if ((L & 1) == 0) {
            { pg8::Gemm gm{(const bf16_t*)WSP(WS_XN), (const bf16_t*)WSP(WS_WIE) + (size_t)e * EVEN_PAD * DM, MTOK, EVEN_PAD, DM}; pg8::StaticOrder S; S.init(MTOK, EVEN_PAD, mk_grid(), mk_bid());
              pg8::EpiBf16<0> E{(bf16_t*)WSP(WS_QKV), EVEN_PAD}; pg8::gemm_phase<pg8::EpiBf16<0>, pg8::StaticOrder, true, true>(lds, gm, S, E); }
            grid.sync();
            evenA_phase(lds, (const bf16_t*)WSP(WS_QKV), arg_in(1), arg_in(7) + e * 16, arg_in(8) + e * 2048, arg_in(9) + e * 2048,
                        (const bf16_t*)WSP(WS_CW1) + (size_t)e * 2 * 256 * 2048, (const bf16_t*)WSP(WS_CW2) + (size_t)e * 2 * 64 * 256, (bf16_t*)WSP(WS_KCMP), (bf16_t*)WSP(WS_VCMP), (bf16_t*)WSP(WS_AO));
            grid.sync();
#ifdef DUP_EVENA
            evenA_phase(lds, (const bf16_t*)WSP(WS_QKV), arg_in(1), arg_in(7) + e * 16, arg_in(8) + e * 2048, arg_in(9) + e * 2048,
                        (const bf16_t*)WSP(WS_CW1) + (size_t)e * 2 * 256 * 2048, (const bf16_t*)WSP(WS_CW2) + (size_t)e * 2 * 64 * 256, (bf16_t*)WSP(WS_KCMP), (bf16_t*)WSP(WS_VCMP), (bf16_t*)WSP(WS_AO));
            grid.sync();
#endif
            nsa_phase(lds, (const bf16_t*)WSP(WS_QKV), arg_in(1), (const bf16_t*)WSP(WS_KCMP), (const bf16_t*)WSP(WS_VCMP), (bf16_t*)WSP(WS_AO));
            grid.sync();
#ifdef DUP_NSA
            nsa_phase(lds, (const bf16_t*)WSP(WS_QKV), arg_in(1), (const bf16_t*)WSP(WS_KCMP), (const bf16_t*)WSP(WS_VCMP), (bf16_t*)WSP(WS_AO));
            grid.sync();
#endif
            { pg8::Gemm gm{(const bf16_t*)WSP(WS_AO), (const bf16_t*)WSP(WS_WOE) + (size_t)e * DM * DM, MTOK, DM, DM}; pg8::StaticOrder S; S.init(MTOK, DM, mk_grid(), mk_bid());
              pg8::EpiRes E{(L == 0) ? arg_in(0) : (const float*)arg_out(), arg_out(), DM}; pg8::gemm_phase<pg8::EpiRes, pg8::StaticOrder, true, true>(lds, gm, S, E); }
        } else {
            { pg8::Gemm gm{(const bf16_t*)WSP(WS_XN), (const bf16_t*)WSP(WS_WIO) + (size_t)e * ODD_PAD * DM, MTOK, ODD_PAD, DM}; pg8::StaticOrder S; S.init(MTOK, ODD_PAD, mk_grid(), mk_bid());
              pg8::EpiBf16<0> E{(bf16_t*)WSP(WS_QKV), ODD_PAD}; pg8::gemm_phase<pg8::EpiBf16<0>, pg8::StaticOrder, true, true>(lds, gm, S, E); }
            grid.sync();
            cumsum_phase(lds, (const bf16_t*)WSP(WS_QKV), arg_in(16) + e * 32, (float*)WSP(WS_C));
            grid.sync();
            fox_phase(lds, (const bf16_t*)WSP(WS_QKV), (const float*)WSP(WS_C), (bf16_t*)WSP(WS_AO));
            grid.sync();
#ifdef DUP_FOX
            fox_phase(lds, (const bf16_t*)WSP(WS_QKV), (const float*)WSP(WS_C), (bf16_t*)WSP(WS_AO));
            grid.sync();
#endif
            { pg8::Gemm gm{(const bf16_t*)WSP(WS_AO), (const bf16_t*)WSP(WS_WOO) + (size_t)e * DM * DM, MTOK, DM, DM}; pg8::StaticOrder S; S.init(MTOK, DM, mk_grid(), mk_bid());
              pg8::EpiRes E{(const float*)arg_out(), arg_out(), DM}; pg8::gemm_phase<pg8::EpiRes, pg8::StaticOrder, true, true>(lds, gm, S, E); }
        }
        grid.sync();
        norm_phase(arg_out(), arg_in(3) + L * DM, (bf16_t*)WSP(WS_XN), nullptr);
#ifdef DUP_NORM
        norm_phase(arg_out(), arg_in(3) + L * DM, (bf16_t*)WSP(WS_XN), nullptr);
#endif
        grid.sync();
        { pg8::Gemm gm{(const bf16_t*)WSP(WS_XN), (const bf16_t*)WSP(WS_WUP) + (size_t)L * DFF * DM, MTOK, DFF, DM}; pg8::StaticOrder S; S.init(MTOK, DFF, mk_grid(), mk_bid());
          pg8::EpiBf16<2> E{(bf16_t*)WSP(WS_H), DFF}; pg8::gemm_phase<pg8::EpiBf16<2>, pg8::StaticOrder, true, true>(lds, gm, S, E); }
        grid.sync();
#ifdef DUP_UP
        { pg8::Gemm gm{(const bf16_t*)WSP(WS_XN), (const bf16_t*)WSP(WS_WUP) + (size_t)L * DFF * DM, MTOK, DFF, DM}; pg8::StaticOrder S; S.init(MTOK, DFF, mk_grid(), mk_bid());
          pg8::EpiBf16<2> E{(bf16_t*)WSP(WS_H), DFF}; pg8::gemm_phase<pg8::EpiBf16<2>, pg8::StaticOrder, true, true>(lds, gm, S, E); }
        grid.sync();
#endif
        { pg8::Gemm gm{(const bf16_t*)WSP(WS_H), (const bf16_t*)WSP(WS_WDN) + (size_t)L * DM * DFF, MTOK, DM, DFF}; pg8::StaticOrder S; S.init(MTOK, DM, mk_grid(), mk_bid());
          pg8::EpiRes E{(const float*)arg_out(), arg_out(), DM}; pg8::gemm_phase<pg8::EpiRes, pg8::StaticOrder, true, true>(lds, gm, S, E); }
        grid.sync();
#ifdef DUP_NORM
        if (L < 3) norm_phase(arg_out(), arg_in(2) + (L + 1) * DM, (bf16_t*)WSP(WS_XN), nullptr);
#endif
        if (L < 3) { norm_phase(arg_out(), arg_in(2) + (L + 1) * DM, (bf16_t*)WSP(WS_XN), nullptr); grid.sync(); }
        else norm_phase(arg_out(), arg_in(4), nullptr, arg_out());
    }
#undef WSP
}

extern "C" void kernel_launch(void* const* d_in, const int* in_sizes, int n_in, void* d_out, int out_size, void* d_ws, size_t ws_size, hipStream_t stream) {
    static int grid = 0;
    if (grid == 0) {
        if (n_in != 19 || out_size != MTOK * DM || ws_size < WS_END) { fprintf(stderr, "kernel_launch: unexpected shapes (n_in %d out %d ws %zu)\n", n_in, out_size, ws_size); grid = -1; return; }
        int dev = 0, cus = 0, per_cu = 0;
        (void)hipGetDevice(&dev);
        (void)hipDeviceGetAttribute(&cus, hipDeviceAttributeMultiprocessorCount, dev);
        (void)hipFuncSetAttribute((const void*)fwd_mega, hipFuncAttributeMaxDynamicSharedMemorySize, LDS_BYTES);
        (void)hipOccupancyMaxActiveBlocksPerMultiprocessor(&per_cu, (const void*)fwd_mega, 512, LDS_BYTES);
        if (per_cu < 1) per_cu = 1;
        grid = cus * per_cu;
        fprintf(stderr, "kernel_launch: grid %d (cus %d x %d)\n", grid, cus, per_cu);
    }
    if (grid < 0) return;
    Args a{};
    for (int i = 0; i < 19; ++i) a.in[i] = (const float*)d_in[i];
    a.out = (float*)d_out; a.ws = (unsigned char*)d_ws;
    void* args[] = {&a};
    hipError_t e = hipLaunchCooperativeKernel((void*)fwd_mega, dim3(grid), dim3(512), args, LDS_BYTES, stream);
    if (e != hipSuccess) fprintf(stderr, "cooperative launch failed: %s (grid %d)\n", hipGetErrorString(e), grid);
}
```

Measured before the change: 8.753 ms.

## Replace grid.sync with hierarchical per-XCD barrier and restructure attention loads

Grid-wide cooperative syncs are replaced by a two-level barrier: blocks first count per XCD, then the last arrival on each XCD joins a top-level counter, all through atomics in a zeroed workspace region. The attention inner loop now batches LDS fragment loads for K and V ahead of the MFMA and softmax work, separated by scheduling barriers. NSA keeps its running branch sum in a per-block global scratch buffer instead of registers, which lowers register pressure but adds memory traffic. A memset of the barrier words runs before each launch, and debug variants (VAR, DUP_SYNC) are added.

```diff
diff --git a/kernel.hip b/kernel.hip
--- a/kernel.hip
+++ b/kernel.hip
@@ -350,6 +350,46 @@
             oT[dt] = mfma32(af, __builtin_bit_cast(v8s, w[ks]), oT[dt]);
         }
 }
+
+__device__ __forceinline__ void k_load(const LAS unsigned char* Kt, v8s (&kf)[8], int r32, int hi) {
+    const LAS unsigned char* kb = Kt + r32 * KP + hi * 16;
+#pragma unroll
+    for (int s = 0; s < 4; ++s) { kf[2 * s] = *(const LAS v8s*)(kb + s * 32); kf[2 * s + 1] = *(const LAS v8s*)(kb + 32 * KP + s * 32); }
+}
+__device__ __forceinline__ void qk_mma(const v8s (&kf)[8], const v8s (&qf)[4], v16f& p0, v16f& p1) {
+    v16f z;
+#pragma unroll
+    for (int r = 0; r < 16; ++r) z[r] = 0.f;
+    p0 = z; p1 = z;
+#pragma unroll
+    for (int s = 0; s < 4; ++s) { p0 = mfma32(kf[2 * s], qf[s], p0); p1 = mfma32(kf[2 * s + 1], qf[s], p1); }
+}
+__device__ __forceinline__ void v_load(const LAS unsigned char* Vt, v4s (&vf)[16], int lane) {
+    const int hi = lane >> 5;
+    const LAS unsigned char* vb = Vt + (4 * hi + ((lane & 15) >> 2)) * 64 + (16 * ((lane >> 4) & 1) + 4 * (lane & 3)) * 2;
+#pragma unroll
+    for (int ks = 0; ks < 4; ++ks)
+#pragma unroll
+        for (int dt = 0; dt < 2; ++dt) {
+            const int kvb = 16 * (ks & 1) + 32 * (ks >> 1);
+            vf[4 * ks + 2 * dt] = trrd(vb + dt * VHB + kvb * 64); vf[4 * ks + 2 * dt + 1] = trrd(vb + dt * VHB + (kvb + 8) * 64);
+        }
+}
+__device__ __forceinline__ void pv_mma(const v4s (&vf)[16], const v16f& p0, const v16f& p1, v16f (&oT)[2]) {
+    v4u w[4];
+    w[0] = (v4u){pkbf(p0[0], p0[1]), pkbf(p0[2], p0[3]), pkbf(p0[4], p0[5]), pkbf(p0[6], p0[7])};
+    w[1] = (v4u){pkbf(p0[8], p0[9]), pkbf(p0[10], p0[11]), pkbf(p0[12], p0[13]), pkbf(p0[14], p0[15])};
+    w[2] = (v4u){pkbf(p1[0], p1[1]), pkbf(p1[2], p1[3]), pkbf(p1[4], p1[5]), pkbf(p1[6], p1[7])};
+    w[3] = (v4u){pkbf(p1[8], p1[9]), pkbf(p1[10], p1[11]), pkbf(p1[12], p1[13]), pkbf(p1[14], p1[15])};
+#pragma unroll
+    for (int ks = 0; ks < 4; ++ks)
+#pragma unroll
+        for (int dt = 0; dt < 2; ++dt) {
+            const v4s lo = vf[4 * ks + 2 * dt], h4 = vf[4 * ks + 2 * dt + 1];
+            const v8s af = (v8s){lo[0], lo[1], lo[2], lo[3], h4[0], h4[1], h4[2], h4[3]};
+            oT[dt] = mfma32(af, __builtin_bit_cast(v8s, w[ks]), oT[dt]);
+        }
+}
 __device__ __forceinline__ float max3f(float a, float b, float c) { return __builtin_fmaxf(__builtin_fmaxf(a, b), c); }
 __device__ __forceinline__ void softmax_step(v16f& p0, v16f& p1, v16f (&oT)[2], float& m, float& l, bool rowok) {
     float a = max3f(p0[0], p0[1], p1[0]), b = max3f(p0[2], p0[3], p1[1]); a = max3f(a, p1[2], p1[3]);
@@ -388,7 +428,7 @@
     const int b = 16 + (int)v; return b < 31 ? b : 31;
 }
 
-template <bool AUX, class Seq, class Sc>
+template <bool AUX, int VAR = 0, class Seq, class Sc>
 __device__ __forceinline__ void attn_engine(LAS unsigned char* lds, const bf16_t* Kg, const bf16_t* Vg, int pitch, const float* auxg, Seq seq, const v8s (&qf)[4],
                                             v16f (&oT)[2], float& m, float& l, const Sc& sc, int tid, int lane) {
     const int r32 = lane & 31, hi = lane >> 5;
@@ -412,11 +452,14 @@
         const int b2_ = (bi >= 1) ? bi - 1 : 2, b1_ = (bi == 2) ? 0 : bi + 1; int t3_ = -1; \
         if (tnn >= 0) { st_k(lds + ATT_K + b2_ * KTB, kr, tid); st_v(lds + ATT_V + b2_ * VTB, vr, tid); if (AUX && tid < 64) AUXL[b2_ * 64 + tid] = ar; \
             t3_ = seq.pop(); \
-            if (t3_ >= 0) { kr = ld_tile(Kg, 64 * t3_, pitch, tid); vr = ld_tile(Vg, 64 * t3_, pitch, tid); if (AUX && tid < 64) ar = auxg[64 * t3_ + tid]; } } \
-        const bool actn_ = (tn >= 0) && sc.active(tn); \
-        if (actn_) qk_tile(lds + ATT_K + b1_ * KTB, qf, N0, N1, r32, hi); \
+            if (t3_ >= 0 && VAR != 3) { kr = ld_tile(Kg, 64 * t3_, pitch, tid); vr = ld_tile(Vg, 64 * t3_, pitch, tid); if (AUX && tid < 64) ar = auxg[64 * t3_ + tid]; } } \
+        const bool actn_ = (tn >= 0) && sc.active(tn), actc_ = sc.active(tc); \
+        v8s kf_[8]; v4s vf_[16]; \
+        if (actn_) { k_load(lds + ATT_K + b1_ * KTB, kf_, r32, hi); __builtin_amdgcn_sched_barrier(0); if (VAR != 2) qk_mma(kf_, qf, N0, N1); else { N0 = oT[0] + __builtin_bit_cast(v4f, kf_[0])[0]; N1 = oT[1] + __builtin_bit_cast(v4f, kf_[5])[1]; } } \
         __builtin_amdgcn_sched_barrier(0); \
-        if (sc.active(tc)) { softmax_step(C0, C1, oT, m, l, sc.rowok(tc)); pv_tile(lds + ATT_V + bi * VTB, C0, C1, oT, lane); } \
+        if (actc_) v_load(lds + ATT_V + bi * VTB, vf_, lane); \
+        __builtin_amdgcn_sched_barrier(0); \
+        if (actc_) { if (VAR != 1) softmax_step(C0, C1, oT, m, l, sc.rowok(tc)); if (VAR != 2) pv_mma(vf_, C0, C1, oT); else { oT[0] = oT[0] + C0 * __builtin_bit_cast(v2u, vf_[3])[0]; oT[1] = oT[1] + C1 * __builtin_bit_cast(v2u, vf_[9])[1]; } } \
         if (actn_) sc.apply(N0, N1, tn, AUXL + b1_ * 64); \
         tc = tn; tn = tnn; tnn = t3_; bi = b1_; \
         if (tc < 0) break; }
@@ -474,6 +517,7 @@
     }
 };
 
+template <int VAR = 0>
 __device__ __forceinline__ void fox_phase(LAS unsigned char* lds, const bf16_t* QKV, const float* CL2, bf16_t* AO) {
     const int w = __builtin_amdgcn_readfirstlane(mk_ltid() >> 6);
     for (int j = mk_bid(); j < NB * 32 * 16; j += mk_grid()) {
@@ -492,7 +536,7 @@
         for (int r = 0; r < 16; ++r) { oT[0][r] = 0.f; oT[1][r] = 0.f; }
         float m = -INFINITY, l = 0.f;
         const FoxSc sc{qw0, qpos, hi};
-        attn_engine<true>(lds, Kg, Vg, ODD_PAD, CL2 + (size_t)(b * 32 + h) * SEQ, RangeSeq{0, (q0 + 256) / 64 - 1}, qf, oT, m, l, sc, tid, lane);
+        attn_engine<true, VAR>(lds, Kg, Vg, ODD_PAD, CL2 + (size_t)(b * 32 + h) * SEQ, RangeSeq{0, (q0 + 256) / 64 - 1}, qf, oT, m, l, sc, tid, lane);
         l += __shfl_xor(l, 32);
         const float inv = 1.f / l;
         oT[0] = oT[0] * inv; oT[1] = oT[1] * inv;
@@ -630,7 +674,7 @@
     __device__ __forceinline__ void apply(v16f& p0, v16f& p1, int t, const LAS float*) const { apply_tab(p0, p1, t); }
 };
 
-__device__ __forceinline__ void nsa_phase(LAS unsigned char* lds, const bf16_t* QKV, const float* relb, const bf16_t* KCMP, const bf16_t* VCMP, bf16_t* AO) {
+__device__ __forceinline__ void nsa_phase(LAS unsigned char* lds, const bf16_t* QKV, const float* relb, const bf16_t* KCMP, const bf16_t* VCMP, bf16_t* AO, float* SCRG) {
     const int w = __builtin_amdgcn_readfirstlane(mk_ltid() >> 6);
     LAS unsigned char* KT = lds + ATT_K; LAS unsigned char* VT = lds + ATT_V;
     LAS float* TS = (LAS float*)(lds + NSA_OFF_TS); LAS float* TW = (LAS float*)(lds + NSA_OFF_TW); LAS unsigned* IMP = (LAS unsigned*)(lds + NSA_OFF_IMP);
@@ -640,7 +684,8 @@
     for (int u = mk_bid(); u < 1024; u += mk_grid()) {
         const int qblk = 127 - (u >> 3), b = (u >> 1) & 3, g = u & 1;
         const int hq = 8 * g + w, q0 = 32 * qblk, bg = b * 2 + g;
-        v8s qf[4]; v16f ot[2], oT[2];
+        v8s qf[4]; v16f oT[2];
+        float* SCR = SCRG + (size_t)mk_bid() * (512 * 32);
         {
             const int tid = mk_ltid(), lane = tid & 63, r32 = lane & 31, hi = lane >> 5, qpos = q0 + r32;
             __syncthreads();
@@ -654,8 +699,6 @@
             const bf16_t* Qrow = QKV + (size_t)(b * SEQ + qpos) * EVEN_PAD;
 #pragma unroll
             for (int s = 0; s < 4; ++s) qf[s] = *(const v8s*)(Qrow + E_QB + hq * 64 + hi * 8 + s * 16);
-#pragma unroll
-            for (int r = 0; r < 16; ++r) { ot[0][r] = 0.f; ot[1][r] = 0.f; }
         }
         const bf16_t* Kc = KCMP + (size_t)bg * 256 * 64; const bf16_t* Vc = VCMP + (size_t)bg * 256 * 64;
         const int nct = (2 * qblk) / 64 + 1;
@@ -690,6 +733,8 @@
             const int tid = mk_ltid(), lane = tid & 63, r32 = lane & 31, hi = lane >> 5, qpos = q0 + r32; const LAS float* tb = TS + w * NSA_TS + 64;
             const float mu = (m == -INFINITY) ? 0.f : m, il = (l > 0.f) ? 1.f / l : 0.f;
             const float gt0 = NSA_GATE(0);
+#pragma unroll
+            for (int r = 0; r < 16; ++r) { oT[0][r] = 0.f; oT[1][r] = 0.f; }
             __syncthreads();
             v4u kr = ld_tile(Kc, 0, 64, tid), vr = ld_tile(Vc, 0, 64, tid);
             for (int t = 0; t < nct; ++t) {
@@ -714,8 +759,10 @@
                     lds_add(IMP + r32 * 64 + sb0 + 1, e0); if (sb1 + 1 < 64) lds_add(IMP + r32 * 64 + sb1 + 1, e1);
                 }
                 p0 = p0 * gt0; p1 = p1 * gt0;
-                pv_tile(VT + buf * VTB, p0, p1, ot, lane);
+                pv_tile(VT + buf * VTB, p0, p1, oT, lane);
             }
+#pragma unroll
+            for (int r = 0; r < 16; ++r) { SCR[r * 512 + tid] = oT[0][r]; SCR[(16 + r) * 512 + tid] = oT[1][r]; }
         }
         __syncthreads();
 #pragma unroll 1
@@ -743,7 +790,8 @@
             attn_engine<false>(lds, Kg, Vg, EVEN_PAD, nullptr, MaskSeq{uni}, qf, oT, m, l, sc, tid, lane);
             l += __shfl_xor(l, 32);
             const float scl = (l > 0.f) ? NSA_GATE(1) / l : 0.f;
-            ot[0] = ot[0] + oT[0] * scl; ot[1] = ot[1] + oT[1] * scl;
+#pragma unroll
+            for (int r = 0; r < 16; ++r) { SCR[r * 512 + tid] += oT[0][r] * scl; SCR[(16 + r) * 512 + tid] += oT[1][r] * scl; }
         }
         {
             const int tid = mk_ltid(), lane = tid & 63, r32 = lane & 31, hi = lane >> 5, qpos = q0 + r32;
@@ -755,16 +803,89 @@
             attn_engine<false>(lds, Kg, Vg, EVEN_PAD, nullptr, RangeSeq{(q0 >= 511) ? ((q0 - 511) >> 6) : 0, (q0 + 31) >> 6}, qf, oT, m, l, sc, tid, lane);
             l += __shfl_xor(l, 32);
             const float scl = (l > 0.f) ? NSA_GATE(2) / l : 0.f;
-            ot[0] = ot[0] + oT[0] * scl; ot[1] = ot[1] + oT[1] * scl;
-            store_o(AO + (size_t)(b * SEQ + qpos) * DM + 1024 + hq * 64, ot, hi);
-        }
-    }
+#pragma unroll
+            for (int r = 0; r < 16; ++r) { oT[0][r] = SCR[r * 512 + tid] + oT[0][r] * scl; oT[1][r] = SCR[(16 + r) * 512 + tid] + oT[1][r] * scl; }
+            store_o(AO + (size_t)(b * SEQ + qpos) * DM + 1024 + hq * 64, oT, hi);
+        }
+    }
+}
+
+__device__ __forceinline__ unsigned xb_ld(unsigned* p)              { return __hip_atomic_load(p, __ATOMIC_RELAXED, __HIP_MEMORY_SCOPE_AGENT); }
+__device__ __forceinline__ unsigned xb_add(unsigned* p, unsigned v) { return __hip_atomic_fetch_add(p, v, __ATOMIC_RELAXED, __HIP_MEMORY_SCOPE_AGENT); }
+__device__ __forceinline__ unsigned xb_xcc_id() { return (unsigned)__builtin_amdgcn_s_getreg((3 << 11) | 20) & 0xFu; }
+#define XB_TMO      128
+#define XB_XCNT(j)  (256  + 64 * (j))
+#define XB_XSUB(j)  (1280 + 64 * (j))
+#define XB_XGEN(j)  (2304 + 64 * (j))
+#define XB_TOP      3328
+#define XB_TOPGEN   3392
+#define XCD_BAR_WORDS 3456
+#define XB_SPIN_CAP (1u << 18)
+
+#define XB_SPIN(cond, bar) do { unsigned _sp = 0; while (cond) { __builtin_amdgcn_s_sleep(1); \
+    if ((++_sp & 255u) == 0u) { if (xb_ld(&(bar)[XB_TMO])) break; if (_sp > XB_SPIN_CAP) { atomicAdd(&(bar)[XB_TMO], 1u); break; } } } } while (0)
+
+struct XcdBarrier {
+    unsigned* bar; unsigned x;
+    volatile LAS unsigned* st;
+};
+
+__device__ __forceinline__ XcdBarrier xcd_barrier_post(unsigned* bar, volatile LAS unsigned* st) {
+    XcdBarrier b; b.bar = bar; b.x = xb_xcc_id(); b.st = st;
+    if (threadIdx.x == 0) (void)xb_add(&bar[XB_XCNT(b.x)], 1u);
+    return b;
+}
+__device__ __forceinline__ void xcd_barrier_complete(unsigned* bar, unsigned x, unsigned& nloc, unsigned& nx) {
+    const unsigned G = gridDim.x * gridDim.y * gridDim.z;
+    unsigned sum, cnt, mine, sp = 0u;
+    for (;;) {
+        sum = 0u; cnt = 0u; mine = 0u;
+#pragma unroll
+        for (unsigned j = 0; j < 16; ++j) { const unsigned c = xb_ld(&bar[XB_XCNT(j)]); sum += c; cnt += (c > 0u) ? 1u : 0u; mine = (j == x) ? c : mine; }
+        if (sum == G) break;
+        __builtin_amdgcn_s_sleep(1);
+        if ((++sp & 255u) == 0u) { if (xb_ld(&bar[XB_TMO])) break; if (sp > XB_SPIN_CAP) { atomicAdd(&bar[XB_TMO], 1u); break; } }
+    }
+    nloc = mine > 0u ? mine : 1u; nx = cnt > 0u ? cnt : 1u;
+}
+
+__device__ __forceinline__ void xcd_barrier(const XcdBarrier& b) {
+    asm volatile("s_waitcnt vmcnt(0)" ::: "memory");
+    __syncthreads();
+    if (threadIdx.x == 0) {
+        unsigned* bar = b.bar;
+        __builtin_amdgcn_s_waitcnt(0);
+        unsigned nloc = b.st[0], nx = b.st[1];
+        if (nloc == 0u) { xcd_barrier_complete(bar, b.x, nloc, nx); b.st[0] = nloc; b.st[1] = nx; }
+        const unsigned old = xb_add(&bar[XB_XSUB(b.x)], 1u);
+        const unsigned gen = old / nloc;
+        if (old + 1u == (gen + 1u) * nloc) {
+            __builtin_amdgcn_fence(__ATOMIC_RELEASE, "agent");
+            asm volatile("s_waitcnt vmcnt(0)" ::: "memory");
+            const unsigned og = xb_add(&bar[XB_TOP], 1u);
+            const unsigned tg = og / nx;
+            if (og + 1u == (tg + 1u) * nx) xb_add(&bar[XB_TOPGEN], 1u);
+            else XB_SPIN(xb_ld(&bar[XB_TOPGEN]) == tg, bar);
+            __builtin_amdgcn_fence(__ATOMIC_ACQUIRE, "agent");
+            xb_add(&bar[XB_XGEN(b.x)], 1u);
+            asm volatile("s_waitcnt vmcnt(0)" ::: "memory");
+        } else {
+            XB_SPIN(xb_ld(&bar[XB_XGEN(b.x)]) == gen, bar);
+            __builtin_amdgcn_fence(__ATOMIC_ACQUIRE, "agent");
+            asm volatile("s_waitcnt vmcnt(0)" ::: "memory");
+        }
+    }
+    __syncthreads();
 }
 
 __global__ void __launch_bounds__(512, 2) fwd_mega(Args a_unused) {
     extern __shared__ __attribute__((aligned(16))) unsigned char lds_raw[];
     LAS unsigned char* lds = (LAS unsigned char*)lds_raw;
     cg::grid_group grid = cg::this_grid();
+    volatile LAS unsigned* xst = (volatile LAS unsigned*)(lds + LDS_BYTES - 64);
+    if (threadIdx.x < 2) xst[threadIdx.x] = 0u;
+    __syncthreads();
+    XcdBarrier xb = xcd_barrier_post((unsigned*)arg_ws(), xst);
 #define WSP(off) (arg_ws() + (off))
     prologue_phase(lds);
 #ifdef DUP_PRO
@@ -778,59 +899,62 @@
         if ((L & 1) == 0) {
             { pg8::Gemm gm{(const bf16_t*)WSP(WS_XN), (const bf16_t*)WSP(WS_WIE) + (size_t)e * EVEN_PAD * DM, MTOK, EVEN_PAD, DM}; pg8::StaticOrder S; S.init(MTOK, EVEN_PAD, mk_grid(), mk_bid());
               pg8::EpiBf16<0> E{(bf16_t*)WSP(WS_QKV), EVEN_PAD}; pg8::gemm_phase<pg8::EpiBf16<0>, pg8::StaticOrder, true, true>(lds, gm, S, E); }
-            grid.sync();
+            xcd_barrier(xb);
             evenA_phase(lds, (const bf16_t*)WSP(WS_QKV), arg_in(1), arg_in(7) + e * 16, arg_in(8) + e * 2048, arg_in(9) + e * 2048,
                         (const bf16_t*)WSP(WS_CW1) + (size_t)e * 2 * 256 * 2048, (const bf16_t*)WSP(WS_CW2) + (size_t)e * 2 * 64 * 256, (bf16_t*)WSP(WS_KCMP), (bf16_t*)WSP(WS_VCMP), (bf16_t*)WSP(WS_AO));
-            grid.sync();
+            xcd_barrier(xb);
 #ifdef DUP_EVENA
             evenA_phase(lds, (const bf16_t*)WSP(WS_QKV), arg_in(1), arg_in(7) + e * 16, arg_in(8) + e * 2048, arg_in(9) + e * 2048,
                         (const bf16_t*)WSP(WS_CW1) + (size_t)e * 2 * 256 * 2048, (const bf16_t*)WSP(WS_CW2) + (size_t)e * 2 * 64 * 256, (bf16_t*)WSP(WS_KCMP), (bf16_t*)WSP(WS_VCMP), (bf16_t*)WSP(WS_AO));
-            grid.sync();
+            xcd_barrier(xb);
 #endif
-            nsa_phase(lds, (const bf16_t*)WSP(WS_QKV), arg_in(1), (const bf16_t*)WSP(WS_KCMP), (const bf16_t*)WSP(WS_VCMP), (bf16_t*)WSP(WS_AO));
-            grid.sync();
+            nsa_phase(lds, (const bf16_t*)WSP(WS_QKV), arg_in(1), (const bf16_t*)WSP(WS_KCMP), (const bf16_t*)WSP(WS_VCMP), (bf16_t*)WSP(WS_AO), (float*)WSP(WS_XN));
+            xcd_barrier(xb);
 #ifdef DUP_NSA
-            nsa_phase(lds, (const bf16_t*)WSP(WS_QKV), arg_in(1), (const bf16_t*)WSP(WS_KCMP), (const bf16_t*)WSP(WS_VCMP), (bf16_t*)WSP(WS_AO));
-            grid.sync();
+            nsa_phase(lds, (const bf16_t*)WSP(WS_QKV), arg_in(1), (const bf16_t*)WSP(WS_KCMP), (const bf16_t*)WSP(WS_VCMP), (bf16_t*)WSP(WS_AO), (float*)WSP(WS_XN));
+            xcd_barrier(xb);
 #endif
             { pg8::Gemm gm{(const bf16_t*)WSP(WS_AO), (const bf16_t*)WSP(WS_WOE) + (size_t)e * DM * DM, MTOK, DM, DM}; pg8::StaticOrder S; S.init(MTOK, DM, mk_grid(), mk_bid());
               pg8::EpiRes E{(L == 0) ? arg_in(0) : (const float*)arg_out(), arg_out(), DM}; pg8::gemm_phase<pg8::EpiRes, pg8::StaticOrder, true, true>(lds, gm, S, E); }
         } else {
             { pg8::Gemm gm{(const bf16_t*)WSP(WS_XN), (const bf16_t*)WSP(WS_WIO) + (size_t)e * ODD_PAD * DM, MTOK, ODD_PAD, DM}; pg8::StaticOrder S; S.init(MTOK, ODD_PAD, mk_grid(), mk_bid());
               pg8::EpiBf16<0> E{(bf16_t*)WSP(WS_QKV), ODD_PAD}; pg8::gemm_phase<pg8::EpiBf16<0>, pg8::StaticOrder, true, true>(lds, gm, S, E); }
-            grid.sync();
+            xcd_barrier(xb);
             cumsum_phase(lds, (const bf16_t*)WSP(WS_QKV), arg_in(16) + e * 32, (float*)WSP(WS_C));
-            grid.sync();
+            xcd_barrier(xb);
             fox_phase(lds, (const bf16_t*)WSP(WS_QKV), (const float*)WSP(WS_C), (bf16_t*)WSP(WS_AO));
-            grid.sync();
+            xcd_barrier(xb);
 #ifdef DUP_FOX
-            fox_phase(lds, (const bf16_t*)WSP(WS_QKV), (const float*)WSP(WS_C), (bf16_t*)WSP(WS_AO));
-            grid.sync();
+            fox_phase<DUP_FOX>(lds, (const bf16_t*)WSP(WS_QKV), (const float*)WSP(WS_C), (bf16_t*)WSP(WS_XN));
+            xcd_barrier(xb);
+#endif
+#ifdef DUP_SYNC
+            for (int i_ = 0; i_ < 20; ++i_) xcd_barrier(xb);
 #endif
             { pg8::Gemm gm{(const bf16_t*)WSP(WS_AO), (const bf16_t*)WSP(WS_WOO) + (size_t)e * DM * DM, MTOK, DM, DM}; pg8::StaticOrder S; S.init(MTOK, DM, mk_grid(), mk_bid());
               pg8::EpiRes E{(const float*)arg_out(), arg_out(), DM}; pg8::gemm_phase<pg8::EpiRes, pg8::StaticOrder, true, true>(lds, gm, S, E); }
         }
-        grid.sync();
+        xcd_barrier(xb);
         norm_phase(arg_out(), arg_in(3) + L * DM, (bf16_t*)WSP(WS_XN), nullptr);
 #ifdef DUP_NORM
         norm_phase(arg_out(), arg_in(3) + L * DM, (bf16_t*)WSP(WS_XN), nullptr);
 #endif
-        grid.sync();
+        xcd_barrier(xb);
         { pg8::Gemm gm{(const bf16_t*)WSP(WS_XN), (const bf16_t*)WSP(WS_WUP) + (size_t)L * DFF * DM, MTOK, DFF, DM}; pg8::StaticOrder S; S.init(MTOK, DFF, mk_grid(), mk_bid());
           pg8::EpiBf16<2> E{(bf16_t*)WSP(WS_H), DFF}; pg8::gemm_phase<pg8::EpiBf16<2>, pg8::StaticOrder, true, true>(lds, gm, S, E); }
-        grid.sync();
+        xcd_barrier(xb);
 #ifdef DUP_UP
         { pg8::Gemm gm{(const bf16_t*)WSP(WS_XN), (const bf16_t*)WSP(WS_WUP) + (size_t)L * DFF * DM, MTOK, DFF, DM}; pg8::StaticOrder S; S.init(MTOK, DFF, mk_grid(), mk_bid());
           pg8::EpiBf16<2> E{(bf16_t*)WSP(WS_H), DFF}; pg8::gemm_phase<pg8::EpiBf16<2>, pg8::StaticOrder, true, true>(lds, gm, S, E); }
-        grid.sync();
+        xcd_barrier(xb);
 #endif
         { pg8::Gemm gm{(const bf16_t*)WSP(WS_H), (const bf16_t*)WSP(WS_WDN) + (size_t)L * DM * DFF, MTOK, DM, DFF}; pg8::StaticOrder S; S.init(MTOK, DM, mk_grid(), mk_bid());
           pg8::EpiRes E{(const float*)arg_out(), arg_out(), DM}; pg8::gemm_phase<pg8::EpiRes, pg8::StaticOrder, true, true>(lds, gm, S, E); }
-        grid.sync();
+        xcd_barrier(xb);
 #ifdef DUP_NORM
         if (L < 3) norm_phase(arg_out(), arg_in(2) + (L + 1) * DM, (bf16_t*)WSP(WS_XN), nullptr);
 #endif
-        if (L < 3) { norm_phase(arg_out(), arg_in(2) + (L + 1) * DM, (bf16_t*)WSP(WS_XN), nullptr); grid.sync(); }
+        if (L < 3) { norm_phase(arg_out(), arg_in(2) + (L + 1) * DM, (bf16_t*)WSP(WS_XN), nullptr); xcd_barrier(xb); }
         else norm_phase(arg_out(), arg_in(4), nullptr, arg_out());
     }
 #undef WSP
@@ -850,6 +974,7 @@
         fprintf(stderr, "kernel_launch: grid %d (cus %d x %d)\n", grid, cus, per_cu);
     }
     if (grid < 0) return;
+    if (hipMemsetAsync(d_ws, 0, 16384, stream) != hipSuccess) { fprintf(stderr, "kernel_launch: memset of the barrier words failed\n"); return; }
     Args a{};
     for (int i = 0; i < 19; ++i) a.in[i] = (const float*)d_in[i];
     a.out = (float*)d_out; a.ws = (unsigned char*)d_ws;
```

New measurement: 8.319 ms. 1.05x faster.
